# Kernel optimization log

Measured on AMD Instinct MI355X. Metric: run time of the kernel, lower is better.

Reference implementation:

```python
import jax, jax.numpy as jnp
from jax import lax
import numpy as np

D_MODEL = 1024
BATCH = 16
SEQ = 2048
DEPTH = 2

GRID_W = 64
CTX_LEN = 256
HEAD_DIM = 64
ROPE_THETA = 10000.0
NORM_EPS = 1e-6
Q_BLOCK = 128

A_HEADS = 8
A_KV_HEADS = 2
A_Q_W = A_HEADS * HEAD_DIM
A_KV_W = A_KV_HEADS * HEAD_DIM
B_HEADS = 8
B_Q_LORA = 384
B_KV_LORA = 256
B_NOPE = 64
B_ROPE = 32
B_V = 64
C_HEADS = 8
C_W = C_HEADS * HEAD_DIM
C_DECAY_LORA = 64
C_AAA_LORA = 64
C_GATE_LORA = 128
C_GN_EPS = 64e-5
D_HEADS = 8
D_W = D_HEADS * HEAD_DIM
NA_ROWS = 8
NA_COLS = 16

N_BRANCH = 4
BRANCH_W = 512
D_FF = 4 * D_MODEL

A_IN = A_Q_W + 2 * A_KV_W
B_IN = B_Q_LORA + B_KV_LORA + B_ROPE
C_IN = 3 * C_W + 2 * C_DECAY_LORA + 2 * C_AAA_LORA + C_GATE_LORA
D_IN = 3 * D_W
GATE_IN = N_BRANCH * D_MODEL
N_IN = A_IN + B_IN + C_IN + D_IN + GATE_IN


def _split(p, widths):
    cuts = [int(v) for v in np.cumsum(widths)[:-1]]
    return jnp.split(p, cuts, axis=-1)


def rms_norm(x, g):
    xf = x.astype(jnp.float32)
    y = xf * lax.rsqrt(jnp.mean(xf * xf, axis=-1, keepdims=True) + NORM_EPS)
    return (y * g.astype(jnp.float32)).astype(x.dtype)


def modulate(h, shift, scale):
    return h * (1 + scale) + shift


def _rope_1d(x, pos):
    half = x.shape[-1] // 2
    inv = ROPE_THETA ** (-jnp.arange(half, dtype=jnp.float32) / half)
    ang = pos.astype(jnp.float32)[:, None] * inv[None, :]
    cos = jnp.cos(ang)[None, :, None, :]
    sin = jnp.sin(ang)[None, :, None, :]
    xf = x.astype(jnp.float32)
    x1, x2 = xf[..., :half], xf[..., half:]
    return jnp.concatenate([x1 * cos - x2 * sin, x1 * sin + x2 * cos], -1).astype(x.dtype)


def rope_2d(x, rows, cols):
    h = x.shape[-1] // 2
    return jnp.concatenate([_rope_1d(x[..., :h], rows), _rope_1d(x[..., h:], cols)], -1)


def block_attention(q, k, v):
    b, tq, hk, g, d = q.shape
    nb = tq // Q_BLOCK
    kf = k.astype(jnp.float32)
    vf = v.astype(jnp.float32)
    qb = jnp.moveaxis(q.reshape(b, nb, Q_BLOCK, hk, g, d), 1, 0)
    scale = d ** -0.5

    def one_block(qi):
        s = jnp.einsum('bqkgd,bskd->bkgqs', qi.astype(jnp.float32), kf) * scale
        p = jax.nn.softmax(s, axis=-1)
        return jnp.einsum('bkgqs,bskd->bqkgd', p, vf)

    o = lax.map(one_block, qb)
    return jnp.moveaxis(o, 0, 1).reshape(b, tq, hk * g * v.shape[-1]).astype(q.dtype)


def _gqa_heads(p, q_gain, k_gain, rows, cols):
    b, t, _ = p.shape
    q, k, v = _split(p, (A_Q_W, A_KV_W, A_KV_W))
    q = rms_norm(q.reshape(b, t, A_HEADS, HEAD_DIM), q_gain)
    k = rms_norm(k.reshape(b, t, A_KV_HEADS, HEAD_DIM), k_gain)
    v = v.reshape(b, t, A_KV_HEADS, HEAD_DIM)
    if rows is not None:
        q = rope_2d(q, rows, cols)
        k = rope_2d(k, rows, cols)
    return q.reshape(b, t, A_KV_HEADS, A_HEADS // A_KV_HEADS, HEAD_DIM), k, v


def gqa_mixer(p_lat, p_ctx, q_gain, k_gain, rows, cols, with_ctx):
    ql, kl, vl = _gqa_heads(p_lat, q_gain, k_gain, rows, cols)
    qc, kc, vc = _gqa_heads(p_ctx, q_gain, k_gain, None, None)
    o_lat = block_attention(ql, jnp.concatenate([kc, kl], 1), jnp.concatenate([vc, vl], 1))
    o_ctx = block_attention(qc, kc, vc) if with_ctx else None
    return o_lat, o_ctx


def _mla_heads(p, q_gain, kv_gain, w_q_up, w_kv_up, rows, cols):
    b, t, _ = p.shape
    cq, ckv, kr = _split(p, (B_Q_LORA, B_KV_LORA, B_ROPE))
    q = (rms_norm(cq, q_gain) @ w_q_up).reshape(b, t, B_HEADS, B_NOPE + B_ROPE)
    kv = (rms_norm(ckv, kv_gain) @ w_kv_up).reshape(b, t, B_HEADS, B_NOPE + B_V)
    q_nope, q_rope = q[..., :B_NOPE], q[..., B_NOPE:]
    k_nope, v = kv[..., :B_NOPE], kv[..., B_NOPE:]
    k_rope = kr.reshape(b, t, 1, B_ROPE)
    if rows is not None:
        q_rope = rope_2d(q_rope, rows, cols)
        k_rope = rope_2d(k_rope, rows, cols)
    k = jnp.concatenate([k_nope, jnp.broadcast_to(k_rope, (b, t, B_HEADS, B_ROPE))], -1)
    q = jnp.concatenate([q_nope, q_rope], -1)
    return q[:, :, :, None, :], k, v


def mla_mixer(p_lat, p_ctx, q_gain, kv_gain, w_q_up, w_kv_up, rows, cols, with_ctx):
    ql, kl, vl = _mla_heads(p_lat, q_gain, kv_gain, w_q_up, w_kv_up, rows, cols)
    qc, kc, vc = _mla_heads(p_ctx, q_gain, kv_gain, w_q_up, w_kv_up, None, None)
    o_lat = block_attention(ql, jnp.concatenate([kc, kl], 1), jnp.concatenate([vc, vl], 1))
    o_ctx = block_attention(qc, kc, vc) if with_ctx else None
    return o_lat, o_ctx


def _rwkv_prepare(z, mu, w0, w_decay, a0, w_aaa, w_gate, k_k, k_a):
    f = lambda t: t.astype(jnp.float32)
    b, t, _ = z.shape
    zf = f(z)
    zp = jnp.pad(zf, ((0, 0), (1, 1), (0, 0)))
    zf = zf + (0.5 * (zp[:, :-2] + zp[:, 2:]) - zf) * f(mu)
    r, k, v, w_lo_f, w_lo_b, a_lo_f, a_lo_b, g_lo = _split(
        zf, (C_W, C_W, C_W, C_DECAY_LORA, C_DECAY_LORA, C_AAA_LORA, C_AAA_LORA, C_GATE_LORA))
    heads = lambda u: u.reshape(b, t, C_HEADS, HEAD_DIM)
    kk = heads(k * f(k_k))
    kk = kk / jnp.maximum(jnp.sqrt(jnp.sum(kk * kk, -1, keepdims=True)), 1e-12)
    decays, aas, ks = [], [], []
    for d, (w_lo, a_lo) in enumerate(((w_lo_f, a_lo_f), (w_lo_b, a_lo_b))):
        logw = -jax.nn.softplus(-(f(w0[d]) + jnp.tanh(w_lo) @ f(w_decay[d]))) - 0.5
        decays.append(heads(jnp.exp(-jnp.exp(logw))))
        a = jax.nn.sigmoid(f(a0[d]) + a_lo @ f(w_aaa[d]))
        aas.append(heads(a))
        ks.append(heads(k * (1 + (a - 1) * f(k_a))))
    g = jax.nn.sigmoid(g_lo) @ f(w_gate)
    return heads(r), heads(v), kk, ks, decays, aas, g


def _wkv_scan(r, w, k, v, kk, a, s0, reverse):
    def step(S, inp):
        r_t, w_t, k_t, v_t, kk_t, a_t = inp
        sa = jnp.einsum('bhvk,bhk->bhv', S, kk_t)
        S = (S * w_t[:, :, None, :] - sa[..., None] * (kk_t * a_t)[:, :, None, :]
             + v_t[..., None] * k_t[:, :, None, :])
        return S, jnp.einsum('bhvk,bhk->bhv', S, r_t)
    xs = tuple(jnp.moveaxis(u, 1, 0) for u in (r, w, k, v, kk, a))
    S, ys = lax.scan(step, s0, xs, reverse=reverse)
    return jnp.moveaxis(ys, 0, 1), S


def _rwkv_out(y, r, v, ks, g, r_k, gn_w, gn_b, dtype):
    b, t = y.shape[:2]
    mean = jnp.mean(y, -1, keepdims=True)
    var = jnp.mean(jnp.square(y - mean), -1, keepdims=True)
    yn = ((y - mean) * lax.rsqrt(var + C_GN_EPS)).reshape(b, t, C_W)
    yn = yn * gn_w.astype(jnp.float32) + gn_b.astype(jnp.float32)
    bonus = jnp.sum(r * (ks[0] + ks[1]) * r_k.astype(jnp.float32), -1, keepdims=True) * v
    return ((yn + bonus.reshape(b, t, C_W)) * g).astype(dtype)


def rwkv_mixer(z_lat, z_ctx, mu, w0, w_decay, a0, w_aaa, w_gate, k_k, k_a, r_k, gn_w, gn_b, with_ctx):
    rl, vl, kkl, ksl, wl, al, gl = _rwkv_prepare(z_lat, mu, w0, w_decay, a0, w_aaa, w_gate, k_k, k_a)
    rc, vc, kkc, ksc, wc, ac, gc = _rwkv_prepare(z_ctx, mu, w0, w_decay, a0, w_aaa, w_gate, k_k, k_a)
    s0 = jnp.zeros((z_lat.shape[0], C_HEADS, HEAD_DIM, HEAD_DIM), jnp.float32)
    y_lat, y_ctx = [], []
    for d in range(2):
        rev = d == 1
        yc, s_ctx = _wkv_scan(rc, wc[d], ksc[d], vc, kkc, ac[d], s0, rev)
        yl, _ = _wkv_scan(rl, wl[d], ksl[d], vl, kkl, al[d], s_ctx, rev)
        y_lat.append(yl)
        y_ctx.append(yc)
    o_lat = _rwkv_out(y_lat[0] + y_lat[1], rl, vl, ksl, gl, r_k, gn_w, gn_b, z_lat.dtype)
    o_ctx = _rwkv_out(y_ctx[0] + y_ctx[1], rc, vc, ksc, gc, r_k, gn_w, gn_b, z_ctx.dtype) if with_ctx else None
    return o_lat, o_ctx


def _heads(u, h):
    b, n, _ = u.shape
    return u.reshape(b, n, h, -1)


def nat_mixer(p_lat, p_ctx, rel_bias, with_ctx):
    ql, kl, vl = [_heads(u, D_HEADS) for u in _split(p_lat, (D_W, D_W, D_W))]
    qc, kc, vc = [_heads(u, D_HEADS) for u in _split(p_ctx, (D_W, D_W, D_W))]
    b, s, h, d = ql.shape
    n_rows = s // GRID_W
    kr = min(NA_ROWS, n_rows)
    n_nb = kr * NA_COLS
    scale = d ** -0.5
    kcf, vcf = kc.astype(jnp.float32), vc.astype(jnp.float32)
    qg = jnp.moveaxis(ql.reshape(b, n_rows, GRID_W, h, d), 1, 0)
    kg = kl.astype(jnp.float32).reshape(b, n_rows, GRID_W, h, d)
    vg = vl.astype(jnp.float32).reshape(b, n_rows, GRID_W, h, d)
    col = jnp.arange(GRID_W)
    col_idx = jnp.clip(col - NA_COLS // 2, 0, GRID_W - NA_COLS)[:, None] + jnp.arange(NA_COLS)[None, :]
    dcol = col_idx - col[:, None] + (NA_COLS - 1)

    def one_row(args):
        r, q_r = args
        q_r = q_r.astype(jnp.float32)
        r0 = jnp.clip(r - kr // 2, 0, n_rows - kr)
        k_nb = lax.dynamic_slice_in_dim(kg, r0, kr, axis=1)[:, :, col_idx]
        v_nb = lax.dynamic_slice_in_dim(vg, r0, kr, axis=1)[:, :, col_idx]
        drow = r0 + jnp.arange(kr) - r + (NA_ROWS - 1)
        bias = rel_bias[:, drow[None, :, None], dcol[:, None, :]].astype(jnp.float32)
        s_nb = (jnp.einsum('bqhd,brqjhd->bhqrj', q_r, k_nb) * scale + bias[None]).reshape(b, h, GRID_W, n_nb)
        s_cx = jnp.einsum('bqhd,bchd->bhqc', q_r, kcf) * scale
        pr = jax.nn.softmax(jnp.concatenate([s_nb, s_cx], -1), axis=-1)
        p_nb = pr[..., :n_nb].reshape(b, h, GRID_W, kr, NA_COLS)
        return (jnp.einsum('bhqrj,brqjhd->bqhd', p_nb, v_nb)
                + jnp.einsum('bhqc,bchd->bqhd', pr[..., n_nb:], vcf))

    o = lax.map(one_row, (jnp.arange(n_rows), qg))
    o_lat = jnp.moveaxis(o, 0, 1).reshape(b, s, h * d).astype(p_lat.dtype)
    o_ctx = block_attention(qc[:, :, :, None, :], kc, vc) if with_ctx else None
    return o_lat, o_ctx


def _merge(outs, gate_logits, w_branch, w_out):
    b, t, _ = gate_logits.shape
    gates = jax.nn.sigmoid(gate_logits).reshape(b, t, N_BRANCH, D_MODEL)
    y = gates[:, :, 0] * (outs[0] @ w_branch[0])
    for i in range(1, N_BRANCH):
        y = y + gates[:, :, i] * (outs[i] @ w_branch[i])
    return y @ w_out


def _mlp(h, w1, w2):
    return jnp.square(jax.nn.relu(h @ w1)) @ w2


def _layer(x, xc, rows, cols, mod_lat, mod_ctx, lp, last):
    sh1, sc1, gt1, sh2, sc2, gt2 = jnp.split(mod_lat, 6, axis=-1)
    csh1, csc1, cgt1, csh2, csc2, cgt2 = jnp.split(mod_ctx, 6, axis=-1)
    with_ctx = not last
    p_l = modulate(rms_norm(x, lp['g_norm1']), sh1, sc1) @ lp['w_in']
    p_c = modulate(rms_norm(xc, lp['g_norm1']), csh1, csc1) @ lp['w_in']
    a_l, b_l, c_l, d_l, g_l = _split(p_l, (A_IN, B_IN, C_IN, D_IN, GATE_IN))
    a_c, b_c, c_c, d_c, g_c = _split(p_c, (A_IN, B_IN, C_IN, D_IN, GATE_IN))
    oa = gqa_mixer(a_l, a_c, lp['a_q_gain'], lp['a_k_gain'], rows, cols, with_ctx)
    ob = mla_mixer(b_l, b_c, lp['b_q_gain'], lp['b_kv_gain'], lp['b_w_q_up'], lp['b_w_kv_up'], rows, cols, with_ctx)
    oc = rwkv_mixer(c_l, c_c, lp['c_mu'], lp['c_w0'], lp['c_w_decay'], lp['c_a0'], lp['c_w_aaa'], lp['c_w_gate'],
                    lp['c_k_k'], lp['c_k_a'], lp['c_r_k'], lp['c_gn_w'], lp['c_gn_b'], with_ctx)
    od = nat_mixer(d_l, d_c, lp['d_rel_bias'], with_ctx)
    x = x + gt1 * _merge((oa[0], ob[0], oc[0], od[0]), g_l, lp['w_branch'], lp['w_out'])
    x = x + gt2 * _mlp(modulate(rms_norm(x, lp['g_norm2']), sh2, sc2), lp['w_mlp1'], lp['w_mlp2'])
    if last:
        return x, None
    xc = xc + cgt1 * _merge((oa[1], ob[1], oc[1], od[1]), g_c, lp['w_branch'], lp['w_out'])
    xc = xc + cgt2 * _mlp(modulate(rms_norm(xc, lp['g_norm2']), csh2, csc2), lp['w_mlp1'], lp['w_mlp2'])
    return x, xc


def setup_inputs(seed: int = 0) -> dict:
    key = jax.random.key(seed)
    keys = iter(jax.random.split(key, 48))
    L, D = DEPTH, D_MODEL

    def nrm(shape, std):
        return std * jax.random.normal(next(keys), shape, jnp.float32)

    def gain(shape):
        return 1.0 + 0.05 * jax.random.normal(next(keys), shape, jnp.float32)

    return {
        'x': nrm((BATCH, SEQ, D), 1.0),
        'c': nrm((BATCH, D), 1.0),
        'ctx': nrm((BATCH, CTX_LEN, D), 1.0),
        'c_ctx': nrm((D,), 1.0),
        'w_ada': nrm((L, D, 6 * D), 0.5 * D ** -0.5),
        'b_ada': nrm((L, 6 * D), 0.02),
        'g_norm1': gain((L, D)),
        'g_norm2': gain((L, D)),
        'w_in': nrm((L, D, N_IN), D ** -0.5),
        'a_q_gain': gain((L, HEAD_DIM)),
        'a_k_gain': gain((L, HEAD_DIM)),
        'b_q_gain': gain((L, B_Q_LORA)),
        'b_kv_gain': gain((L, B_KV_LORA)),
        'b_w_q_up': nrm((L, B_Q_LORA, B_HEADS * (B_NOPE + B_ROPE)), B_Q_LORA ** -0.5),
        'b_w_kv_up': nrm((L, B_KV_LORA, B_HEADS * (B_NOPE + B_V)), B_KV_LORA ** -0.5),
        'c_mu': jax.random.uniform(next(keys), (L, C_IN), jnp.float32),
        'c_w0': jax.random.uniform(next(keys), (L, 2, C_W), jnp.float32, minval=-6.0, maxval=-1.0),
        'c_w_decay': nrm((L, 2, C_DECAY_LORA, C_W), 0.1),
        'c_a0': nrm((L, 2, C_W), 0.5),
        'c_w_aaa': nrm((L, 2, C_AAA_LORA, C_W), 0.5 * C_AAA_LORA ** -0.5),
        'c_w_gate': nrm((L, C_GATE_LORA, C_W), C_GATE_LORA ** -0.5),
        'c_k_k': 0.85 + nrm((L, C_W), 0.05),
        'c_k_a': gain((L, C_W)),
        'c_r_k': nrm((L, C_HEADS, HEAD_DIM), 0.1),
        'c_gn_w': gain((L, C_W)),
        'c_gn_b': nrm((L, C_W), 0.02),
        'd_rel_bias': nrm((L, D_HEADS, 2 * NA_ROWS - 1, 2 * NA_COLS - 1), 0.2),
        'w_branch': nrm((L, N_BRANCH, BRANCH_W, D), BRANCH_W ** -0.5),
        'w_out': nrm((L, D, D), D ** -0.5),
        'w_mlp1': nrm((L, D, D_FF), D ** -0.5),
        'w_mlp2': nrm((L, D_FF, D), D_FF ** -0.5),
        'g_final': gain((D,)),
    }


def reference(x, c, ctx, c_ctx, w_ada, b_ada, g_norm1, g_norm2, w_in, a_q_gain, a_k_gain, b_q_gain, b_kv_gain,
              b_w_q_up, b_w_kv_up, c_mu, c_w0, c_w_decay, c_a0, c_w_aaa, c_w_gate, c_k_k, c_k_a, c_r_k,
              c_gn_w, c_gn_b, d_rel_bias, w_branch, w_out, w_mlp1, w_mlp2, g_final):
    s = x.shape[1]
    t = jnp.arange(s)
    rows = t // GRID_W
    cols = t % GRID_W
    xc = ctx
    for l in range(DEPTH):
        mod_lat = (jax.nn.silu(c) @ w_ada[l] + b_ada[l])[:, None, :]
        mod_ctx = (jax.nn.silu(c_ctx) @ w_ada[l] + b_ada[l])[None, None, :]
        lp = dict(g_norm1=g_norm1[l], g_norm2=g_norm2[l], w_in=w_in[l],
                  a_q_gain=a_q_gain[l], a_k_gain=a_k_gain[l],
                  b_q_gain=b_q_gain[l], b_kv_gain=b_kv_gain[l], b_w_q_up=b_w_q_up[l], b_w_kv_up=b_w_kv_up[l],
                  c_mu=c_mu[l], c_w0=c_w0[l], c_w_decay=c_w_decay[l], c_a0=c_a0[l], c_w_aaa=c_w_aaa[l],
                  c_w_gate=c_w_gate[l], c_k_k=c_k_k[l], c_k_a=c_k_a[l], c_r_k=c_r_k[l],
                  c_gn_w=c_gn_w[l], c_gn_b=c_gn_b[l], d_rel_bias=d_rel_bias[l],
                  w_branch=w_branch[l], w_out=w_out[l], w_mlp1=w_mlp1[l], w_mlp2=w_mlp2[l])
        x, xc = _layer(x, xc, rows, cols, mod_lat, mod_ctx, lp, l == DEPTH - 1)
    return rms_norm(x, g_final)
```

## Files before the change

### kernel.hip

```cpp
#include <hip/hip_runtime.h>
#include <hip/hip_cooperative_groups.h>
#include <stdint.h>
#include <cstdio>
namespace cg = cooperative_groups;

typedef unsigned short u16;
typedef __attribute__((ext_vector_type(8))) short bf16x8;
typedef __attribute__((ext_vector_type(4))) float f32x4;
typedef __attribute__((ext_vector_type(2))) float v2f;
#define DI __device__ __forceinline__

constexpr int SMEM_BYTES = 73728;
constexpr int SMEM_DYN = SMEM_BYTES + 64;
constexpr int DM = 1024, TL = 2304;
constexpr int BC = 8, NCHUNK = 2, TC = BC * TL;
constexpr int NP = 4992;
constexpr int PA_Q = 0, PA_K = 512, PA_V = 640, PB_CQ = 768, PB_CKV = 1152, PB_KR = 1408;
constexpr int PC_R = 1440, PC_K = 1952, PC_V = 2464, PC_WLO = 2976, PC_ALO = 3104, PC_GLO = 3232;
constexpr int PD_Q = 3360, PD_K = 3872, PD_V = 4384;
constexpr int O_A = 0, O_B = 768, O_C = 1440, O_D = 3360;

constexpr int W_IN = 0, W_G = 5111808, W_QUP = 9306112, W_KVUP = 9601024, W_GATE = 9863168, W_DEC = 9928704,
              W_AAA = 9994240, W_BR = 10059776, W_OUT = 12156928, W_1 = 13205504, W_2 = 17399808, W_TOTAL = 21594112;

constexpr size_t OFF_MOD = 0;
constexpr size_t OFF_CTR = 835584;
constexpr size_t OFF_BAR = 851968;
constexpr size_t OFF_ROPE = 1048576;
constexpr size_t OFF_W = 2097152;
constexpr size_t OFF_H = OFF_W + (size_t)2 * W_TOTAL * 2;
constexpr size_t OFF_P = OFF_H + (size_t)TC * 1024 * 2;
constexpr size_t OFF_KA = OFF_P + (size_t)TC * NP * 2;
constexpr size_t OFF_VTA = OFF_KA + (size_t)BC * 2 * TL * 64 * 2;
constexpr size_t OFF_QB = OFF_VTA + (size_t)BC * 2 * TL * 64 * 2;
constexpr size_t OFF_KB = OFF_QB + (size_t)TC * 768 * 2;
constexpr size_t OFF_VTB = OFF_KB + (size_t)TC * 768 * 2;
constexpr size_t OFF_VTD = OFF_VTB + (size_t)TC * 512 * 2;
constexpr size_t OFF_GL = OFF_VTD + (size_t)TC * 512 * 2;
constexpr size_t OFF_G = OFF_GL + (size_t)TC * 128 * 2;
constexpr size_t OFF_YF = OFF_G + (size_t)TC * 512 * 2;
constexpr size_t OFF_YB = OFF_YF + (size_t)TC * 512 * 2;
constexpr size_t OFF_BON = OFF_YB + (size_t)TC * 512 * 2;
constexpr size_t OFF_XC = OFF_BON + (size_t)TC * 16 * 4;
constexpr size_t OFF_END = OFF_XC + (size_t)BC * 256 * 1024 * 4;
constexpr size_t OFF_YM = OFF_QB;

struct Params {
  const float* in[32];
  float* out;
  unsigned char* ws;
};

DI u16 f2bf(float f) { uint32_t u = __float_as_uint(f); u += 0x7fffu + ((u >> 16) & 1u); return (u16)(u >> 16); }
DI float bf2f(u16 h) { return __uint_as_float(((uint32_t)h) << 16); }
DI uint32_t pack2(float a, float b) { return (uint32_t)f2bf(a) | ((uint32_t)f2bf(b) << 16); }
DI float lo2f(uint32_t u) { return __uint_as_float(u << 16); }
DI float hi2f(uint32_t u) { return __uint_as_float(u & 0xffff0000u); }
DI float dpp_f(float v, const int ctrl_is_unused) { return v; }
#define DPP_ADD(v, ctrl) ((v) + __int_as_float(__builtin_amdgcn_update_dpp(0, __float_as_int(v), (ctrl), 0xF, 0xF, true)))
DI float row8_sum(float v) {
  v = DPP_ADD(v, 0xB1); v = DPP_ADD(v, 0x4E); v = DPP_ADD(v, 0x141);
  return v;
}
DI float row16_sum(float v) {
  v = DPP_ADD(v, 0xB1); v = DPP_ADD(v, 0x4E); v = DPP_ADD(v, 0x141); v = DPP_ADD(v, 0x140);
  return v;
}
DI float xq_sum(float v) {
  auto r = __builtin_amdgcn_permlane16_swap(__float_as_uint(v), __float_as_uint(v), false, false);
  v = __uint_as_float(r[0]) + __uint_as_float(r[1]);
  auto r2 = __builtin_amdgcn_permlane32_swap(__float_as_uint(v), __float_as_uint(v), false, false);
  return __uint_as_float(r2[0]) + __uint_as_float(r2[1]);
}
DI float xq_max(float v) {
  auto r = __builtin_amdgcn_permlane16_swap(__float_as_uint(v), __float_as_uint(v), false, false);
  v = fmaxf(__uint_as_float(r[0]), __uint_as_float(r[1]));
  auto r2 = __builtin_amdgcn_permlane32_swap(__float_as_uint(v), __float_as_uint(v), false, false);
  return fmaxf(__uint_as_float(r2[0]), __uint_as_float(r2[1]));
}
DI float wave_sum(float v) { return xq_sum(row16_sum(v)); }
DI float quad_sum(float v) {
  v += __int_as_float(__builtin_amdgcn_update_dpp(0, __float_as_int(v), 0xB1, 0xF, 0xF, true));
  v += __int_as_float(__builtin_amdgcn_update_dpp(0, __float_as_int(v), 0x4E, 0xF, 0xF, true));
  return v;
}
DI int otid() { int t = threadIdx.x; asm volatile("" : "+v"(t)); return t; }
DI float sigmoidf_(float x) { return 1.f / (1.f + __expf(-x)); }

DI float* x1_row(const Params& p, int chunk, int row) {
  int bl = row / TL, j = row - bl * TL;
  if (j < 256) return (float*)(p.ws + OFF_XC) + ((size_t)(bl * 256 + j)) * DM;
  return p.out + ((size_t)((chunk * BC + bl) * 2048 + (j - 256))) * DM;
}
DI const float* xin_row(const Params& p, int chunk, int row) {
  int bl = row / TL, j = row - bl * TL;
  int b = chunk * BC + bl;
  if (j < 256) return p.in[2] + ((size_t)(b * 256 + j)) * DM;
  return p.in[0] + ((size_t)(b * 2048 + (j - 256))) * DM;
}
DI int mod_row(int chunk, int row) {
  int bl = row / TL, j = row - bl * TL;
  return (j < 256) ? 16 : (chunk * BC + bl);
}

__constant__ int CONVTAB[16][8] = {
  {8, 1024 * 8992, 0, 1024, 8992, 0, 4896, W_IN},
  {8, 1024 * 8992, 0, 1024, 8992, 4896, 4096, W_G},
  {13, 384 * 768, 0, 384, 768, 0, 768, W_QUP},
  {14, 256 * 1024, 0, 256, 1024, 0, 1024, W_KVUP},
  {20, 128 * 512, 0, 128, 512, 0, 512, W_GATE},
  {17, 2 * 64 * 512, 0, 64, 512, 0, 512, W_DEC},
  {17, 2 * 64 * 512, 64 * 512, 64, 512, 0, 512, W_DEC + 512 * 64},
  {19, 2 * 64 * 512, 0, 64, 512, 0, 512, W_AAA},
  {19, 2 * 64 * 512, 64 * 512, 64, 512, 0, 512, W_AAA + 512 * 64},
  {27, 4 * 512 * 1024, 0, 512, 1024, 0, 1024, W_BR},
  {27, 4 * 512 * 1024, 512 * 1024, 512, 1024, 0, 1024, W_BR + 1024 * 512},
  {27, 4 * 512 * 1024, 2 * 512 * 1024, 512, 1024, 0, 1024, W_BR + 2 * 1024 * 512},
  {27, 4 * 512 * 1024, 3 * 512 * 1024, 512, 1024, 0, 1024, W_BR + 3 * 1024 * 512},
  {28, 1024 * 1024, 0, 1024, 1024, 0, 1024, W_OUT},
  {29, 1024 * 4096, 0, 1024, 4096, 0, 4096, W_1},
  {30, 4096 * 1024, 0, 4096, 1024, 0, 1024, W_2},
};
constexpr int CONV_TILES_PER_LAYER = 1232 + 1024 + 72 + 64 + 16 + 8 + 8 + 8 + 8 + 128 * 4 + 256 + 1024 + 1024;

__device__ void conv_tile(const float* __restrict__ src, int ld, int k0, int n0, int ncols, u16* __restrict__ dst, int K,
                          float* tile, const int tid) {
  {
    const int c4 = (tid & 15) * 4;
#pragma unroll
    for (int i = 0; i < 4; ++i) {
      int r = (tid >> 4) + 16 * i;
      float4 v = make_float4(0.f, 0.f, 0.f, 0.f);
      if (n0 + c4 < ncols) v = *(const float4*)(src + (size_t)(k0 + r) * ld + n0 + c4);
      tile[r * 65 + c4 + 0] = v.x; tile[r * 65 + c4 + 1] = v.y; tile[r * 65 + c4 + 2] = v.z; tile[r * 65 + c4 + 3] = v.w;
    }
  }
  __syncthreads();
  {
    const int n = tid >> 2, kc = (tid & 3) * 16;
    if (n0 + n < ncols) {
      uint32_t w[8];
#pragma unroll
      for (int i = 0; i < 8; ++i) w[i] = pack2(tile[(kc + 2 * i) * 65 + n], tile[(kc + 2 * i + 1) * 65 + n]);
      uint4* d = (uint4*)(dst + (size_t)(n0 + n) * K + k0 + kc);
      d[0] = make_uint4(w[0], w[1], w[2], w[3]);
      d[1] = make_uint4(w[4], w[5], w[6], w[7]);
    }
  }
  __syncthreads();
}

__device__ void phase0(const Params& p, unsigned char* smem) {
  float* fsm = (float*)smem;
  const int tid = otid();
  const int n_conv = 2 * CONV_TILES_PER_LAYER;
  const int n_pad = 2 * 48;
  const int n_ada = 2 * 16 * 24;
  const int total = n_conv + n_pad + n_ada + 1;
  u16* wbase = (u16*)(p.ws + OFF_W);
  for (int it = blockIdx.x; it < total; it += gridDim.x) {
    if (it < n_conv) {
      int l = it / CONV_TILES_PER_LAYER, r = it - l * CONV_TILES_PER_LAYER;
      int job = 0;
      for (; job < 16; ++job) {
        int nt = (CONVTAB[job][3] >> 6) * ((CONVTAB[job][6] + 63) >> 6);
        if (r < nt) break;
        r -= nt;
      }
      const int K = CONVTAB[job][3], ld = CONVTAB[job][4], col0 = CONVTAB[job][5], ncols = CONVTAB[job][6];
      const int nkt = K >> 6;
      const int kt = r % nkt, ntile = r / nkt;
      const float* src = p.in[CONVTAB[job][0]] + (size_t)l * CONVTAB[job][1] + CONVTAB[job][2] + col0;
      u16* dst = wbase + (size_t)l * W_TOTAL + CONVTAB[job][7];
      conv_tile(src, ld, kt * 64, ntile * 64, ncols, dst, K, fsm, tid);
    } else if (it < n_conv + n_pad) {
      int r = it - n_conv;
      int l = r / 48, q = r - l * 48;
      u16* dst = wbase + (size_t)l * W_TOTAL + W_IN + (size_t)(4896 + q * 2) * 1024;
      *(uint4*)(dst + tid * 8) = make_uint4(0, 0, 0, 0);
    } else if (it < n_conv + n_pad + n_ada) {
      int r = it - n_conv - n_pad;
      int l = r / 384; r -= l * 384;
      int kc = r / 24, nb = r - kc * 24;
      for (int idx = tid; idx < 17 * 64; idx += 256) {
        int rr = idx >> 6, k = idx & 63;
        float cv = (rr < 16) ? p.in[1][rr * 1024 + kc * 64 + k] : p.in[3][kc * 64 + k];
        fsm[idx] = cv / (1.f + expf(-cv));
      }
      __syncthreads();
      const int n = nb * 256 + tid;
      float acc[17];
#pragma unroll
      for (int i = 0; i < 17; ++i) acc[i] = 0.f;
      const float* wp = p.in[4] + ((size_t)l * 1024 + kc * 64) * 6144 + n;
#pragma unroll 4
      for (int k = 0; k < 64; ++k) {
        float w = wp[(size_t)k * 6144];
#pragma unroll
        for (int i = 0; i < 17; ++i) acc[i] += fsm[i * 64 + k] * w;
      }
      float bias = (kc == 0) ? p.in[5][l * 6144 + n] : 0.f;
      float* mod = (float*)(p.ws + OFF_MOD);
#pragma unroll
      for (int i = 0; i < 17; ++i) atomicAdd(&mod[(size_t)(l * 17 + i) * 6144 + n], acc[i] + bias);
      __syncthreads();
    } else {
      float* ra = (float*)(p.ws + OFF_ROPE);
      float* rb = ra + 64 * 16 * 2;
      for (int idx = tid; idx < 64 * 16; idx += 256) {
        int pos = idx >> 4, i = idx & 15;
        float inv = powf(10000.f, -(float)i / 16.f);
        float ang = (float)pos * inv;
        ra[idx * 2] = cosf(ang); ra[idx * 2 + 1] = sinf(ang);
      }
      for (int idx = tid; idx < 64 * 8; idx += 256) {
        int pos = idx >> 3, i = idx & 7;
        float inv = powf(10000.f, -(float)i / 8.f);
        float ang = (float)pos * inv;
        rb[idx * 2] = cosf(ang); rb[idx * 2 + 1] = sinf(ang);
      }
    }
  }
}

__device__ void phase_norm(const Params& p, int chunk, int l, int which, bool latonly) {
  const int tid = otid();
  const int lane = tid & 63, wave = tid >> 6;
  const float* g = p.in[which == 0 ? 6 : 7] + l * 1024;
  const float* mod = (const float*)(p.ws + OFF_MOD) + (size_t)l * 17 * 6144;
  u16* H = (u16*)(p.ws + OFF_H);
  for (int row = blockIdx.x * 4 + wave; row < TC; row += gridDim.x * 4) {
    int j = row % TL;
    if (latonly && j < 256) continue;
    const float* src = (which == 0 && l == 0) ? xin_row(p, chunk, row) : (const float*)x1_row(p, chunk, row);
    const float* mr = mod + (size_t)mod_row(chunk, row) * 6144 + which * 3072;
    float4 v[4];
    float ss = 0.f;
#pragma unroll
    for (int i = 0; i < 4; ++i) {
      v[i] = *(const float4*)(src + i * 256 + lane * 4);
      ss += v[i].x * v[i].x + v[i].y * v[i].y + v[i].z * v[i].z + v[i].w * v[i].w;
    }
    ss = wave_sum(ss);
    float rs = rsqrtf(ss * (1.f / 1024.f) + 1e-6f);
#pragma unroll
    for (int i = 0; i < 4; ++i) {
      int c = i * 256 + lane * 4;
      float4 gg = *(const float4*)(g + c);
      float4 sh = *(const float4*)(mr + c);
      float4 sc = *(const float4*)(mr + 1024 + c);
      float a0 = v[i].x * rs * gg.x * (1.f + sc.x) + sh.x;
      float a1 = v[i].y * rs * gg.y * (1.f + sc.y) + sh.y;
      float a2 = v[i].z * rs * gg.z * (1.f + sc.z) + sh.z;
      float a3 = v[i].w * rs * gg.w * (1.f + sc.w) + sh.w;
      *(uint2*)(H + (size_t)row * 1024 + c) = make_uint2(pack2(a0, a1), pack2(a2, a3));
    }
  }
}

__device__ void phase_final(const Params& p, int chunk) {
  const int tid = otid();
  const int lane = tid & 63, wave = tid >> 6;
  const float* g = p.in[31];
  for (int r = blockIdx.x * 4 + wave; r < BC * 2048; r += gridDim.x * 4) {
    float* px = p.out + ((size_t)chunk * BC * 2048 + r) * DM;
    float4 v[4];
    float ss = 0.f;
#pragma unroll
    for (int i = 0; i < 4; ++i) {
      v[i] = *(const float4*)(px + i * 256 + lane * 4);
      ss += v[i].x * v[i].x + v[i].y * v[i].y + v[i].z * v[i].z + v[i].w * v[i].w;
    }
    ss = wave_sum(ss);
    float rs = rsqrtf(ss * (1.f / 1024.f) + 1e-6f);
#pragma unroll
    for (int i = 0; i < 4; ++i) {
      int c = i * 256 + lane * 4;
      float4 gg = *(const float4*)(g + c);
      *(float4*)(px + c) = make_float4(v[i].x * rs * gg.x, v[i].y * rs * gg.y, v[i].z * rs * gg.z, v[i].w * rs * gg.w);
    }
  }
}

#define GEMM_WAIT_VM(n) asm volatile("s_waitcnt vmcnt(" #n ")" ::: "memory")
DI void raw_barrier() { asm volatile("s_waitcnt lgkmcnt(0)" ::: "memory"); __builtin_amdgcn_s_barrier(); }
template <int MI, int NI, bool TR>
DI void gemm_dma(const u16* __restrict__ A, int lda, const u16* __restrict__ Bt, int ldb, int K, f32x4 (&acc)[MI][NI],
                 unsigned char* smem, const int tid) {
  constexpr int BM = 32 * MI, BN = 32 * NI;
  constexpr int SB = (BM + BN) * 64;
  constexpr int NS = (73728 / SB) >= 4 ? 4 : 3;
  constexpr int LA = BM / 64, LB = BN / 64, LPT = LA + LB;
  static_assert(LPT == 3 || LPT == 4 || LPT == 6, "unexpected tile");
  const int lane = tid & 63, wave = tid >> 6, l15 = lane & 15, quad = lane >> 4;
  const int wm = wave >> 1, wn = wave & 1;
  const int drow = tid >> 2;
  const int g4 = (0x1230 >> (((drow >> 2) & 3) * 4)) & 3;
  const int dc = (tid & 3) ^ g4;
  const u16* Asrc = A + (size_t)drow * lda + dc * 8;
  const u16* Bsrc = Bt + (size_t)drow * ldb + dc * 8;
  unsigned char* dstw = smem + (tid & ~63) * 16;
  auto issue = [&](int kt, int buf) {
    const int ko = kt * 32;
#pragma unroll
    for (int j = 0; j < LA; ++j)
      __builtin_amdgcn_global_load_lds((const unsigned*)(Asrc + (size_t)(j * 64) * lda + ko), (unsigned*)(dstw + buf * SB + j * 4096), 16, 0, 0);
#pragma unroll
    for (int j = 0; j < LB; ++j)
      __builtin_amdgcn_global_load_lds((const unsigned*)(Bsrc + (size_t)(j * 64) * ldb + ko), (unsigned*)(dstw + buf * SB + (LA + j) * 4096), 16, 0, 0);
  };
  const int rg4 = (0x1230 >> ((l15 >> 2) * 4)) & 3;
  const int aoff = (wm * 16 * MI + l15) * 64 + ((quad ^ rg4) * 16);
  const int boff = BM * 64 + (wn * 16 * NI + l15) * 64 + ((quad ^ rg4) * 16);
  const int nk = K >> 5;
  GEMM_WAIT_VM(0);
#pragma unroll
  for (int s_ = 0; s_ < NS - 1; ++s_)
    if (s_ < nk) issue(s_, s_);
  int buf = 0;
  for (int kt = 0; kt < nk; ++kt) {
    const int rem = nk - 1 - kt;
    if (NS == 4) {
      if (rem >= 2) { if (LPT == 3) GEMM_WAIT_VM(6); else if (LPT == 4) GEMM_WAIT_VM(8); else GEMM_WAIT_VM(12); }
      else if (rem == 1) { if (LPT == 3) GEMM_WAIT_VM(3); else if (LPT == 4) GEMM_WAIT_VM(4); else GEMM_WAIT_VM(6); }
      else GEMM_WAIT_VM(0);
    } else {
      if (rem >= 1) { if (LPT == 3) GEMM_WAIT_VM(3); else if (LPT == 4) GEMM_WAIT_VM(4); else GEMM_WAIT_VM(6); }
      else GEMM_WAIT_VM(0);
    }
    raw_barrier();
    if (kt + NS - 1 < nk) { int nb = buf + NS - 1; if (nb >= NS) nb -= NS; issue(kt + NS - 1, nb); }
    const unsigned char* st = smem + buf * SB;
    bf16x8 af[MI], bfr[NI];
#pragma unroll
    for (int mi = 0; mi < MI; ++mi) af[mi] = *(const bf16x8*)(st + aoff + mi * 1024);
#pragma unroll
    for (int ni = 0; ni < NI; ++ni) bfr[ni] = *(const bf16x8*)(st + boff + ni * 1024);
#pragma unroll
    for (int mi = 0; mi < MI; ++mi)
#pragma unroll
      for (int ni = 0; ni < NI; ++ni)
        acc[mi][ni] = TR ? __builtin_amdgcn_mfma_f32_16x16x32_bf16(bfr[ni], af[mi], acc[mi][ni], 0, 0, 0)
                         : __builtin_amdgcn_mfma_f32_16x16x32_bf16(af[mi], bfr[ni], acc[mi][ni], 0, 0, 0);
    if (++buf == NS) buf = 0;
  }
  raw_barrier();
}

DI bool tile_map(int t, int nMg, int nNt, bool latonly, int MT, int& mt, int& nt) {
  int x = t & 7, rest = t >> 3;
  int ni = rest & 7, q = rest >> 3;
  int mg = q % nMg, ng = q / nMg;
  nt = ng * 8 + ni;
  if (nt >= nNt) return false;
  int mti = mg * 8 + x;
  if (MT == 128) mt = latonly ? ((mti >> 4) * 18 + 2 + (mti & 15)) : mti;
  else mt = latonly ? ((mti >> 3) * 9 + 1 + (mti & 7)) : mti;
  return true;
}

template <int MI, int NI, bool TR, class Epi>
__device__ void gemm_phase(const u16* A, int lda, const u16* Bt, int K, int N, bool latonly, Epi epi, unsigned char* smem) {
  constexpr int BM = 32 * MI, BN = 32 * NI;
  const int nMg = (BM == 128) ? (latonly ? 16 : 18) : (latonly ? 8 : 9);
  const int nNt = N / BN;
  const int total = 64 * nMg * ((nNt + 7) >> 3);
  const int tid = otid();
  const int lane = tid & 63, wave = tid >> 6, l15 = lane & 15, quad = lane >> 4;
  const int wm = wave >> 1, wn = wave & 1;
  for (int t = blockIdx.x; t < total; t += gridDim.x) {
    int mt, nt;
    if (!tile_map(t, nMg, nNt, latonly, BM, mt, nt)) continue;
    const int m0 = mt * BM, n0 = nt * BN;
    f32x4 acc[MI][NI];
#pragma unroll
    for (int mi = 0; mi < MI; ++mi)
#pragma unroll
      for (int ni = 0; ni < NI; ++ni) acc[mi][ni] = (f32x4){0.f, 0.f, 0.f, 0.f};
    gemm_dma<MI, NI, TR>(A + (size_t)m0 * lda, lda, Bt + (size_t)n0 * K, K, K, acc, smem, tid);
#pragma unroll
    for (int mi = 0; mi < MI; ++mi)
#pragma unroll
      for (int ni = 0; ni < NI; ++ni) {
        if (TR) epi(m0 + wm * 16 * MI + mi * 16 + l15, n0 + wn * 16 * NI + ni * 16 + quad * 4, acc[mi][ni]);
        else epi(m0 + wm * 16 * MI + mi * 16 + quad * 4, n0 + wn * 16 * NI + ni * 16 + l15, acc[mi][ni]);
      }
  }
}

struct EpiStore {
  u16* C; int ldc;
  DI void operator()(int r, int c0, f32x4 v) const {
    *(uint2*)(C + (size_t)r * ldc + c0) = make_uint2(pack2(v[0], v[1]), pack2(v[2], v[3]));
  }
};
struct EpiKV {
  u16* KB; u16* VtB;
  DI void operator()(int r0, int c, f32x4 v) const {
    int bl = r0 / TL, j0 = r0 - bl * TL;
    int head = c >> 7, w = c & 127;
    if (w < 64) {
#pragma unroll
      for (int j = 0; j < 4; ++j) KB[((size_t)(bl * 8 + head) * TL + j0 + j) * 96 + w] = f2bf(v[j]);
    } else {
      *(uint2*)(VtB + ((size_t)(bl * 8 + head) * 64 + (w - 64)) * TL + j0) = make_uint2(pack2(v[0], v[1]), pack2(v[2], v[3]));
    }
  }
};
struct EpiRelu2 {
  u16* C;
  DI void operator()(int r, int c0, f32x4 v) const {
    float t0 = fmaxf(v[0], 0.f), t1 = fmaxf(v[1], 0.f), t2 = fmaxf(v[2], 0.f), t3 = fmaxf(v[3], 0.f);
    *(uint2*)(C + (size_t)r * 4096 + c0) = make_uint2(pack2(t0 * t0, t1 * t1), pack2(t2 * t2, t3 * t3));
  }
};
struct EpiResid {
  Params p; int chunk; const float* mod; int gofs; bool from_input;
  DI void operator()(int r, int c0, f32x4 v) const {
    const float4 gt = *(const float4*)(mod + (size_t)mod_row(chunk, r) * 6144 + gofs + c0);
    float* dst = x1_row(p, chunk, r) + c0;
    const float4 xin = from_input ? *(const float4*)(xin_row(p, chunk, r) + c0) : *(const float4*)dst;
    *(float4*)dst = make_float4(xin.x + gt.x * v[0], xin.y + gt.y * v[1], xin.z + gt.z * v[2], xin.w + gt.w * v[3]);
  }
};

__device__ void phase_merge(const Params& p, int l, bool latonly, unsigned char* smem) {
  const u16* H = (const u16*)(p.ws + OFF_H);
  const u16* P = (const u16*)(p.ws + OFF_P);
  const u16* W = (const u16*)(p.ws + OFF_W) + (size_t)l * W_TOTAL;
  u16* YM = (u16*)(p.ws + OFF_YM);
  const int nMg = latonly ? 16 : 18;
  const int nNt = 16;
  const int total = 64 * nMg * 2;
  const int tid = otid();
  const int lane = tid & 63, wave = tid >> 6, l15 = lane & 15, quad = lane >> 4;
  const int wm = wave >> 1, wn = wave & 1;
  for (int t = blockIdx.x; t < total; t += gridDim.x) {
    int mt, nt;
    if (!tile_map(t, nMg, nNt, latonly, 128, mt, nt)) continue;
    const int m0 = mt * 128, n0 = nt * 64;
    f32x4 y[4][2];
#pragma unroll
    for (int mi = 0; mi < 4; ++mi)
#pragma unroll
      for (int ni = 0; ni < 2; ++ni) y[mi][ni] = (f32x4){0.f, 0.f, 0.f, 0.f};
    for (int i = 0; i < 4; ++i) {
      const int ocol = (i == 0) ? O_A : (i == 1) ? O_B : (i == 2) ? O_C : O_D;
      f32x4 g[4][2], b[4][2];
#pragma unroll
      for (int mi = 0; mi < 4; ++mi)
#pragma unroll
        for (int ni = 0; ni < 2; ++ni) { g[mi][ni] = (f32x4){0.f, 0.f, 0.f, 0.f}; b[mi][ni] = (f32x4){0.f, 0.f, 0.f, 0.f}; }
      gemm_dma<4, 2, true>(H + (size_t)m0 * 1024, 1024, W + W_G + (size_t)(i * 1024 + n0) * 1024, 1024, 1024, g, smem, tid);
      gemm_dma<4, 2, true>(P + (size_t)m0 * NP + ocol, NP, W + W_BR + (size_t)(i * 1024 + n0) * 512, 512, 512, b, smem, tid);
#pragma unroll
      for (int mi = 0; mi < 4; ++mi)
#pragma unroll
        for (int ni = 0; ni < 2; ++ni)
#pragma unroll
          for (int j = 0; j < 4; ++j) y[mi][ni][j] += sigmoidf_(g[mi][ni][j]) * b[mi][ni][j];
    }
#pragma unroll
    for (int mi = 0; mi < 4; ++mi)
#pragma unroll
      for (int ni = 0; ni < 2; ++ni)
        *(uint2*)(YM + (size_t)(m0 + wm * 64 + mi * 16 + l15) * 1024 + n0 + wn * 32 + ni * 16 + quad * 4) =
            make_uint2(pack2(y[mi][ni][0], y[mi][ni][1]), pack2(y[mi][ni][2], y[mi][ni][3]));
  }
}

__device__ void transpose64(const u16* __restrict__ src, int lds_, u16* __restrict__ dst, int ldd, u16* tile, const int tid) {
  {
    const int r = tid >> 2, c = (tid & 3) * 16;
    uint4 a = *(const uint4*)(src + (size_t)r * lds_ + c);
    uint4 b = *(const uint4*)(src + (size_t)r * lds_ + c + 8);
    uint32_t* t32 = (uint32_t*)(tile + r * 66 + c);
    t32[0] = a.x; t32[1] = a.y; t32[2] = a.z; t32[3] = a.w; t32[4] = b.x; t32[5] = b.y; t32[6] = b.z; t32[7] = b.w;
  }
  __syncthreads();
  {
    const int d = tid >> 2, tc = (tid & 3) * 16;
    uint32_t w[8];
#pragma unroll
    for (int i = 0; i < 8; ++i) w[i] = (uint32_t)tile[(tc + 2 * i) * 66 + d] | ((uint32_t)tile[(tc + 2 * i + 1) * 66 + d] << 16);
    uint4* o = (uint4*)(dst + (size_t)d * ldd + tc);
    o[0] = make_uint4(w[0], w[1], w[2], w[3]);
    o[1] = make_uint4(w[4], w[5], w[6], w[7]);
  }
  __syncthreads();
}

__device__ void phase_prep(const Params& p, int l, u16* sm) {
  const int tid = otid();
  const int lane = tid & 63, wave = tid >> 6;
  u16* P = (u16*)(p.ws + OFF_P);
  u16* KA = (u16*)(p.ws + OFF_KA);
  u16* VtA = (u16*)(p.ws + OFF_VTA);
  u16* KB = (u16*)(p.ws + OFF_KB);
  u16* VtD = (u16*)(p.ws + OFF_VTD);
  u16* GL = (u16*)(p.ws + OFF_GL);
  const float* ropeA = (const float*)(p.ws + OFF_ROPE);
  const float* ropeB = ropeA + 64 * 16 * 2;
  const float aqg = p.in[9][l * 64 + lane], akg = p.in[10][l * 64 + lane];
  const float* bqg = p.in[11] + l * 384;
  const float* bkvg = p.in[12] + l * 256;
  const float* mu = p.in[15] + l * 1920;
  for (int tok = blockIdx.x * 4 + wave; tok < TC; tok += gridDim.x * 4) {
    const int bl = tok / TL, j = tok - bl * TL;
    const bool islat = j >= 256;
    const int jj = j - 256;
    const int grow = (jj >> 6) & 31, gcol = jj & 63;
    u16* pr = P + (size_t)tok * NP;
    float ca = 1.f, sa = 0.f;
    if (islat) {
      int pos = (lane < 32) ? grow : gcol;
      ca = ropeA[(pos * 16 + (lane & 15)) * 2];
      sa = ropeA[(pos * 16 + (lane & 15)) * 2 + 1];
    }
    for (int h = 0; h < 10; ++h) {
      float x = bf2f(pr[h * 64 + lane]);
      float ss = wave_sum(x * x);
      float y = x * rsqrtf(ss * (1.f / 64.f) + 1e-6f) * (h < 8 ? aqg : akg);
      float yp = __shfl_xor(y, 16);
      float o = ((lane & 16) == 0) ? (y * ca - yp * sa) : (yp * sa + y * ca);
      if (h < 8) pr[h * 64 + lane] = f2bf(o);
      else KA[((size_t)(bl * 2 + (h - 8)) * TL + j) * 64 + lane] = f2bf(o);
    }
    {
      float x[6], ss = 0.f;
#pragma unroll
      for (int i = 0; i < 6; ++i) { x[i] = bf2f(pr[PB_CQ + lane + 64 * i]); ss += x[i] * x[i]; }
      ss = wave_sum(ss);
      float rs = rsqrtf(ss * (1.f / 384.f) + 1e-6f);
#pragma unroll
      for (int i = 0; i < 6; ++i) pr[PB_CQ + lane + 64 * i] = f2bf(x[i] * rs * bqg[lane + 64 * i]);
    }
    {
      float x[4], ss = 0.f;
#pragma unroll
      for (int i = 0; i < 4; ++i) { x[i] = bf2f(pr[PB_CKV + lane + 64 * i]); ss += x[i] * x[i]; }
      ss = wave_sum(ss);
      float rs = rsqrtf(ss * (1.f / 256.f) + 1e-6f);
#pragma unroll
      for (int i = 0; i < 4; ++i) pr[PB_CKV + lane + 64 * i] = f2bf(x[i] * rs * bkvg[lane + 64 * i]);
    }
    {
      float x = bf2f(pr[PB_KR + (lane & 31)]);
      float xp = __shfl_xor(x, 8);
      float o = x;
      if (islat) {
        int pos = ((lane & 31) < 16) ? grow : gcol;
        float c = ropeB[(pos * 8 + (lane & 7)) * 2], s = ropeB[(pos * 8 + (lane & 7)) * 2 + 1];
        o = ((lane & 8) == 0) ? (x * c - xp * s) : (xp * s + x * c);
      }
      if (lane < 32) {
        u16 ob = f2bf(o);
#pragma unroll
        for (int h = 0; h < 8; ++h) KB[((size_t)(bl * 8 + h) * TL + j) * 96 + 64 + lane] = ob;
      }
    }
    {
      const bool hasp = islat ? (jj > 0) : (j > 0);
      const bool hasn = islat ? (jj < 2047) : (j < 255);
#pragma unroll
      for (int i = 0; i < 2; ++i) {
        int c = lane + 64 * i;
        float cur = bf2f(pr[PC_GLO + c]);
        float pv = hasp ? bf2f(pr[PC_GLO + c - NP]) : 0.f;
        float nv = hasn ? bf2f(pr[PC_GLO + c + NP]) : 0.f;
        float z = cur + (0.5f * (pv + nv) - cur) * mu[1792 + c];
        GL[(size_t)tok * 128 + c] = f2bf(sigmoidf_(z));
      }
    }
  }
  for (int it = blockIdx.x; it < (TC / 64) * 10; it += gridDim.x) {
    int tg = it / 10, hh = it - tg * 10;
    int tok0 = tg * 64, bl = tok0 / TL, j0 = tok0 - bl * TL;
    if (hh < 2) transpose64(P + (size_t)tok0 * NP + PA_V + hh * 64, NP, VtA + ((size_t)(bl * 2 + hh) * 64) * TL + j0, TL, sm, tid);
    else transpose64(P + (size_t)tok0 * NP + PD_V + (hh - 2) * 64, NP, VtD + ((size_t)(bl * 8 + hh - 2) * 64) * TL + j0, TL, sm, tid);
  }
}

template <int DQK, int NQ, int MODE>
__device__ void flash_item(const u16* __restrict__ Qp, int ldq, const u16* __restrict__ Kp, int ldk, const u16* __restrict__ Vtp,
                           int ntiles, u16* __restrict__ Op, int ldo, float scale, bool ropeq, int qtok0,
                           const float* __restrict__ ropeB, int nat_r, const float* __restrict__ bias_g, u16* sm, const int tid) {
  constexpr int KS = DQK / 32;
  constexpr int KROW = DQK + 8;
  constexpr int KCH = (64 * DQK / 8) / 256;
  constexpr int DCH = DQK / 8;
  u16* sK = sm;
  u16* sV = sm + 2 * 64 * KROW;
  float* sBias = (float*)(sm + 2 * 64 * KROW + 2 * 64 * 72);
  const int lane = tid & 63, wave = tid >> 6, l15 = lane & 15, quad = lane >> 4;
  const float L2E = 1.4426950408889634f;
  int r0 = 0;
  if (MODE == 1) {
    r0 = min(max(nat_r - 4, 0), 24);
    for (int i = tid; i < 15 * 31; i += 256) sBias[i] = bias_g[i];
  }
  bf16x8 qf[NQ][KS];
#pragma unroll
  for (int qi = 0; qi < NQ; ++qi) {
    const int row = wave * 16 * NQ + qi * 16 + l15;
#pragma unroll
    for (int ks = 0; ks < KS; ++ks) qf[qi][ks] = *(const bf16x8*)(Qp + (size_t)row * ldq + ks * 32 + quad * 8);
    if (DQK == 96 && ropeq) {
      bf16x8 own = qf[qi][KS - 1];
      bf16x8 par = *(const bf16x8*)(Qp + (size_t)row * ldq + 64 + (quad ^ 1) * 8);
      const int qt = qtok0 + row;
      const int pos = (quad < 2) ? ((qt >> 6) & 31) : (qt & 63);
      bf16x8 res;
#pragma unroll
      for (int i = 0; i < 8; ++i) {
        float c = ropeB[(pos * 8 + i) * 2], s = ropeB[(pos * 8 + i) * 2 + 1];
        float xo = bf2f((u16)own[i]), xp = bf2f((u16)par[i]);
        float o = ((quad & 1) == 0) ? (xo * c - xp * s) : (xp * s + xo * c);
        res[i] = (short)f2bf(o);
      }
      qf[qi][KS - 1] = res;
    }
  }
  auto koff = [&](int t) -> int { return (MODE == 1) ? ((t < 8) ? (256 + (r0 + t) * 64) : ((t - 8) * 64)) : t * 64; };
  uint4 rk[KCH], rv[2];
  auto gload = [&](int t) {
    const int ko = koff(t);
#pragma unroll
    for (int i = 0; i < KCH; ++i) {
      int id = tid + 256 * i;
      int row = id / DCH, c = id - row * DCH;
      rk[i] = *(const uint4*)(Kp + (size_t)(ko + row) * ldk + c * 8);
    }
#pragma unroll
    for (int i = 0; i < 2; ++i) {
      int id = tid + 256 * i;
      int d = id >> 3, c = id & 7;
      rv[i] = *(const uint4*)(Vtp + (size_t)d * TL + ko + c * 8);
    }
  };
  auto sstore = [&](int buf) {
#pragma unroll
    for (int i = 0; i < KCH; ++i) {
      int id = tid + 256 * i;
      int row = id / DCH, c = id - row * DCH;
      *(uint4*)(sK + buf * 64 * KROW + row * KROW + c * 8) = rk[i];
    }
#pragma unroll
    for (int i = 0; i < 2; ++i) {
      int id = tid + 256 * i;
      int d = id >> 3, c = id & 7;
      *(uint4*)(sV + buf * 64 * 72 + d * 72 + c * 8) = rv[i];
    }
  };
  f32x4 o[4][NQ];
  float m[NQ], lsum[NQ];
#pragma unroll
  for (int qi = 0; qi < NQ; ++qi) {
    m[qi] = -INFINITY; lsum[qi] = 0.f;
#pragma unroll
    for (int dt = 0; dt < 4; ++dt) o[dt][qi] = (f32x4){0.f, 0.f, 0.f, 0.f};
  }
  gload(0);
  sstore(0);
  __syncthreads();
  const int qc = wave * 16 + l15;
  const int st = min(max(qc - 8, 0), 48);
  for (int t = 0; t < ntiles; ++t) {
    const int cur = t & 1;
    if (t + 1 < ntiles) gload(t + 1);
    const u16* k_s = sK + cur * 64 * KROW;
    const u16* v_s = sV + cur * 64 * 72;
    f32x4 s[4][NQ];
#pragma unroll
    for (int kt = 0; kt < 4; ++kt) {
#pragma unroll
      for (int qi = 0; qi < NQ; ++qi) s[kt][qi] = (f32x4){0.f, 0.f, 0.f, 0.f};
#pragma unroll
      for (int ks = 0; ks < KS; ++ks) {
        bf16x8 kf = *(const bf16x8*)(k_s + (kt * 16 + l15) * KROW + ks * 32 + quad * 8);
#pragma unroll
        for (int qi = 0; qi < NQ; ++qi) s[kt][qi] = __builtin_amdgcn_mfma_f32_16x16x32_bf16(kf, qf[qi][ks], s[kt][qi], 0, 0, 0);
      }
    }
    if (MODE == 1 && t < 8) {
      const int drow = r0 + t - nat_r + 7;
#pragma unroll
      for (int kt = 0; kt < 4; ++kt)
#pragma unroll
        for (int j = 0; j < 4; ++j) {
          int kc = kt * 16 + quad * 4 + j;
          bool valid = (kc >= st) && (kc < st + 16);
          int bi = drow * 31 + (kc - qc + 15);
          bi = valid ? bi : 0;
          float bv = sBias[bi];
          s[kt][0][j] = valid ? (s[kt][0][j] * scale + bv) : -INFINITY;
        }
    } else {
#pragma unroll
      for (int kt = 0; kt < 4; ++kt)
#pragma unroll
        for (int qi = 0; qi < NQ; ++qi)
#pragma unroll
          for (int j = 0; j < 4; ++j) s[kt][qi][j] *= scale;
    }
    bf16x8 pb[NQ][2];
#pragma unroll
    for (int qi = 0; qi < NQ; ++qi) {
      float mx = -INFINITY;
#pragma unroll
      for (int kt = 0; kt < 4; ++kt)
#pragma unroll
        for (int j = 0; j < 4; ++j) mx = fmaxf(mx, s[kt][qi][j]);
      mx = xq_max(mx);
      const float mnew = fmaxf(m[qi], mx);
      const float alpha = __builtin_amdgcn_exp2f((m[qi] - mnew) * L2E);
      m[qi] = mnew;
      float ps = 0.f;
#pragma unroll
      for (int kt = 0; kt < 4; ++kt)
#pragma unroll
        for (int j = 0; j < 4; ++j) {
          float pv = __builtin_amdgcn_exp2f((s[kt][qi][j] - mnew) * L2E);
          s[kt][qi][j] = pv;
          ps += pv;
        }
      lsum[qi] = lsum[qi] * alpha + ps;
#pragma unroll
      for (int dt = 0; dt < 4; ++dt)
#pragma unroll
        for (int j = 0; j < 4; ++j) o[dt][qi][j] *= alpha;
#pragma unroll
      for (int kk = 0; kk < 2; ++kk) {
        bf16x8 b;
#pragma unroll
        for (int j = 0; j < 4; ++j) {
          b[j] = (short)f2bf(s[2 * kk][qi][j]);
          b[4 + j] = (short)f2bf(s[2 * kk + 1][qi][j]);
        }
        pb[qi][kk] = b;
      }
    }
#pragma unroll
    for (int kk = 0; kk < 2; ++kk)
#pragma unroll
      for (int dt = 0; dt < 4; ++dt) {
        uint2 va = *(const uint2*)(v_s + (dt * 16 + l15) * 72 + (2 * kk) * 16 + quad * 4);
        uint2 vb = *(const uint2*)(v_s + (dt * 16 + l15) * 72 + (2 * kk + 1) * 16 + quad * 4);
        uint4 vv = make_uint4(va.x, va.y, vb.x, vb.y);
        bf16x8 av = __builtin_bit_cast(bf16x8, vv);
#pragma unroll
        for (int qi = 0; qi < NQ; ++qi) o[dt][qi] = __builtin_amdgcn_mfma_f32_16x16x32_bf16(av, pb[qi][kk], o[dt][qi], 0, 0, 0);
      }
    if (t + 1 < ntiles) sstore(cur ^ 1);
    __syncthreads();
  }
#pragma unroll
  for (int qi = 0; qi < NQ; ++qi) {
    float l = xq_sum(lsum[qi]);
    const float inv = 1.f / l;
    const int row = wave * 16 * NQ + qi * 16 + l15;
#pragma unroll
    for (int dt = 0; dt < 4; ++dt)
      *(uint2*)(Op + (size_t)row * ldo + dt * 16 + quad * 4) =
          make_uint2(pack2(o[dt][qi][0] * inv, o[dt][qi][1] * inv), pack2(o[dt][qi][2] * inv, o[dt][qi][3] * inv));
  }
}

__device__ void scan_item(const Params& p, int l, int bl, int h, int dir, unsigned char* smem, const int tid) {
  float* R = (float*)smem;
  float* V = R + 2048;
  float* KK = V + 2048;
  float* KD = KK + 2048;
  float* W = KD + 2048;
  float* T1 = W + 2048;
  float* Y = T1 + 2048;
  float* BONW = Y + 2048;
  u16* XW = (u16*)(BONW + 128);
  u16* XA = XW + 32 * 72;
  const int lane = tid & 63, wave = tid >> 6, l15 = lane & 15, quad = lane >> 4;
  const u16* P = (const u16*)(p.ws + OFF_P);
  u16* Yd = (u16*)(p.ws + (dir ? OFF_YB : OFF_YF));
  float* BON = (float*)(p.ws + OFF_BON);
  const u16* Wl = (const u16*)(p.ws + OFF_W) + (size_t)l * W_TOTAL;
  const float* mu = p.in[15] + l * 1920;
  const int nn = wave * 16 + l15;
  const float w0 = p.in[16][(l * 2 + dir) * 512 + h * 64 + nn];
  const float a0 = p.in[18][(l * 2 + dir) * 512 + h * 64 + nn];
  const float ka = p.in[22][l * 512 + h * 64 + nn];
  const float rk = p.in[23][l * 512 + h * 64 + nn];
  bf16x8 wdec[2], waaa[2];
#pragma unroll
  for (int ks = 0; ks < 2; ++ks) {
    wdec[ks] = *(const bf16x8*)(Wl + W_DEC + ((size_t)dir * 512 + h * 64 + nn) * 64 + ks * 32 + quad * 8);
    waaa[ks] = *(const bf16x8*)(Wl + W_AAA + ((size_t)dir * 512 + h * 64 + nn) * 64 + ks * 32 + quad * 8);
  }
  const int st_t = tid >> 3, part = tid & 7, n0 = part * 8;
  const int rl = lane >> 2, sl = lane & 3, srow = wave * 16 + rl;
  v2f S2[8];
#pragma unroll
  for (int i = 0; i < 8; ++i) S2[i] = (v2f){0.f, 0.f};
  float* MU = (float*)(XA + 32 * 72);
  float* KKC = MU + 320;
  for (int i = tid; i < 384; i += 256) {
    int g = i >> 6, n = i & 63;
    float v;
    if (g == 0) v = mu[h * 64 + n];
    else if (g == 1) v = mu[1024 + h * 64 + n];
    else if (g == 2) v = mu[512 + h * 64 + n];
    else if (g == 3) v = mu[1536 + dir * 64 + n];
    else if (g == 4) v = mu[1664 + dir * 64 + n];
    else v = p.in[21][l * 512 + h * 64 + n];
    MU[i] = v;
  }
  uint4 raw[15];
  auto issue_raw = [&](int cidx) {
    const int seg = cidx >= 8;
    const int cc = seg ? cidx - 8 : cidx, nch = seg ? 64 : 8, len = seg ? 2048 : 256;
    const int tb = bl * TL + (seg ? 256 : 0);
    const int c = dir ? (nch - 1 - cc) : cc;
    const int pos = c * 32 + st_t;
    const bool hasp = pos > 0, hasn = pos < len - 1;
    const u16* rowp = P + (size_t)(tb + pos) * NP + n0;
    const int cols[5] = {PC_R + h * 64, PC_V + h * 64, PC_K + h * 64, PC_WLO + dir * 64, PC_ALO + dir * 64};
#pragma unroll
    for (int g = 0; g < 5; ++g) {
      raw[3 * g] = *(const uint4*)(rowp + cols[g]);
      raw[3 * g + 1] = make_uint4(0, 0, 0, 0);
      raw[3 * g + 2] = make_uint4(0, 0, 0, 0);
      if (hasp) raw[3 * g + 1] = *(const uint4*)(rowp + cols[g] - NP);
      if (hasn) raw[3 * g + 2] = *(const uint4*)(rowp + cols[g] + NP);
    }
  };
  issue_raw(0);
  __syncthreads();

  for (int cidx = 0; cidx < 72; ++cidx) {
    {
      const int seg = cidx >= 8;
      const int cc = seg ? cidx - 8 : cidx, nch = seg ? 64 : 8;
      const int tb = bl * TL + (seg ? 256 : 0);
      const int c = dir ? (nch - 1 - cc) : cc;
      const int pos0 = c * 32;
      {
#define SHIFT8(G, z)                                                                              \
  {                                                                                               \
    const uint4 c4 = raw[3 * (G)], p4 = raw[3 * (G) + 1], n4 = raw[3 * (G) + 2];                  \
    const float4 m0 = *(const float4*)(MU + (G)*64 + n0), m1 = *(const float4*)(MU + (G)*64 + n0 + 4); \
    const float mm[8] = {m0.x, m0.y, m0.z, m0.w, m1.x, m1.y, m1.z, m1.w};                          \
    const uint32_t cu[4] = {c4.x, c4.y, c4.z, c4.w}, pu[4] = {p4.x, p4.y, p4.z, p4.w}, nu[4] = {n4.x, n4.y, n4.z, n4.w}; \
    _Pragma("unroll") for (int i = 0; i < 4; ++i) {                                               \
      float c0 = lo2f(cu[i]), c1 = hi2f(cu[i]);                                                   \
      z[2 * i] = c0 + (0.5f * (lo2f(pu[i]) + lo2f(nu[i])) - c0) * mm[2 * i];                      \
      z[2 * i + 1] = c1 + (0.5f * (hi2f(pu[i]) + hi2f(nu[i])) - c1) * mm[2 * i + 1];              \
    }                                                                                             \
  }
        float z[8];
        SHIFT8(0, z);
        *(float4*)(R + st_t * 64 + n0) = make_float4(z[0], z[1], z[2], z[3]);
        *(float4*)(R + st_t * 64 + n0 + 4) = make_float4(z[4], z[5], z[6], z[7]);
        SHIFT8(1, z);
        *(float4*)(V + st_t * 64 + n0) = make_float4(z[0], z[1], z[2], z[3]);
        *(float4*)(V + st_t * 64 + n0 + 4) = make_float4(z[4], z[5], z[6], z[7]);
        SHIFT8(2, z);
        {
          const float4 k0 = *(const float4*)(KKC + n0), k1 = *(const float4*)(KKC + n0 + 4);
          const float kc[8] = {k0.x, k0.y, k0.z, k0.w, k1.x, k1.y, k1.z, k1.w};
          float q[8], ss = 0.f;
#pragma unroll
          for (int i = 0; i < 8; ++i) { q[i] = z[i] * kc[i]; ss += q[i] * q[i]; }
          *(float4*)(KD + st_t * 64 + n0) = make_float4(z[0], z[1], z[2], z[3]);
          *(float4*)(KD + st_t * 64 + n0 + 4) = make_float4(z[4], z[5], z[6], z[7]);
          ss = row8_sum(ss);
          const float inv = 1.f / fmaxf(sqrtf(ss), 1e-12f);
          *(float4*)(KK + st_t * 64 + n0) = make_float4(q[0] * inv, q[1] * inv, q[2] * inv, q[3] * inv);
          *(float4*)(KK + st_t * 64 + n0 + 4) = make_float4(q[4] * inv, q[5] * inv, q[6] * inv, q[7] * inv);
        }
        SHIFT8(3, z);
        {
          float th[8];
#pragma unroll
          for (int i = 0; i < 8; ++i) th[i] = 1.f - 2.f / (1.f + __expf(2.f * z[i]));
          *(uint4*)(XW + st_t * 72 + n0) = make_uint4(pack2(th[0], th[1]), pack2(th[2], th[3]), pack2(th[4], th[5]), pack2(th[6], th[7]));
        }
        SHIFT8(4, z);
        *(uint4*)(XA + st_t * 72 + n0) = make_uint4(pack2(z[0], z[1]), pack2(z[2], z[3]), pack2(z[4], z[5]), pack2(z[6], z[7]));
#undef SHIFT8
      }
      __syncthreads();
#pragma unroll
      for (int mt = 0; mt < 2; ++mt) {
        f32x4 aw = (f32x4){0.f, 0.f, 0.f, 0.f}, aa = (f32x4){0.f, 0.f, 0.f, 0.f};
#pragma unroll
        for (int ks = 0; ks < 2; ++ks) {
          bf16x8 xw = *(const bf16x8*)(XW + (mt * 16 + l15) * 72 + ks * 32 + quad * 8);
          bf16x8 xa = *(const bf16x8*)(XA + (mt * 16 + l15) * 72 + ks * 32 + quad * 8);
          aw = __builtin_amdgcn_mfma_f32_16x16x32_bf16(xw, wdec[ks], aw, 0, 0, 0);
          aa = __builtin_amdgcn_mfma_f32_16x16x32_bf16(xa, waaa[ks], aa, 0, 0, 0);
        }
#pragma unroll
        for (int j = 0; j < 4; ++j) {
          const int t = mt * 16 + quad * 4 + j;
          const float u = -(w0 + aw[j]);
          const float sp = (u > 20.f) ? u : __logf(1.f + __expf(u));
          const float wv = __expf(-__expf(-sp - 0.5f));
          const float av = 1.f / (1.f + __expf(-(a0 + aa[j])));
          W[t * 64 + nn] = wv;
          T1[t * 64 + nn] = KK[t * 64 + nn] * av;
          const float kd = KD[t * 64 + nn] * (1.f + (av - 1.f) * ka);
          KD[t * 64 + nn] = kd;
          const float bon = row16_sum(R[t * 64 + nn] * kd * rk);
          if (l15 == 0) BONW[wave * 32 + t] = bon;
        }
      }
      if (cidx + 1 < 72) issue_raw(cidx + 1);
      __syncthreads();
      {
        float4 nkk[4];
        float nvv;
        {
          const int i_ = dir ? 31 : 0;
#pragma unroll
          for (int q = 0; q < 4; ++q) nkk[q] = *(const float4*)(KK + i_ * 64 + sl * 16 + q * 4);
          nvv = V[i_ * 64 + srow];
        }
        for (int s = 0; s < 32; ++s) {
          const int i = dir ? (31 - s) : s;
          float4 t1[4], kd[4], w[4], r[4], kk[4];
#pragma unroll
          for (int q = 0; q < 4; ++q) {
            t1[q] = *(const float4*)(T1 + i * 64 + sl * 16 + q * 4);
            kd[q] = *(const float4*)(KD + i * 64 + sl * 16 + q * 4);
            w[q] = *(const float4*)(W + i * 64 + sl * 16 + q * 4);
            r[q] = *(const float4*)(R + i * 64 + sl * 16 + q * 4);
            kk[q] = nkk[q];
          }
          const float vv = nvv;
          v2f sa0 = (v2f){0.f, 0.f}, sa1 = (v2f){0.f, 0.f};
#pragma unroll
          for (int q = 0; q < 4; ++q) {
            sa0 += S2[2 * q] * (v2f){kk[q].x, kk[q].y};
            sa1 += S2[2 * q + 1] * (v2f){kk[q].z, kk[q].w};
          }
          if (s + 1 < 32) {
            const int i_ = dir ? (30 - s) : (s + 1);
#pragma unroll
            for (int q = 0; q < 4; ++q) nkk[q] = *(const float4*)(KK + i_ * 64 + sl * 16 + q * 4);
            nvv = V[i_ * 64 + srow];
          }
          sa0 += sa1;
          const float sa = quad_sum(sa0.x + sa0.y);
          const v2f vv2 = (v2f){vv, vv}, nsa = (v2f){-sa, -sa};
          v2f y0 = (v2f){0.f, 0.f}, y1 = (v2f){0.f, 0.f};
#pragma unroll
          for (int q = 0; q < 4; ++q) {
            v2f ta = vv2 * (v2f){kd[q].x, kd[q].y} + nsa * (v2f){t1[q].x, t1[q].y};
            v2f tb = vv2 * (v2f){kd[q].z, kd[q].w} + nsa * (v2f){t1[q].z, t1[q].w};
            S2[2 * q] = S2[2 * q] * (v2f){w[q].x, w[q].y} + ta;
            S2[2 * q + 1] = S2[2 * q + 1] * (v2f){w[q].z, w[q].w} + tb;
            y0 += S2[2 * q] * (v2f){r[q].x, r[q].y};
            y1 += S2[2 * q + 1] * (v2f){r[q].z, r[q].w};
          }
          y0 += y1;
          const float y = quad_sum(y0.x + y0.y);
          if (sl == 0) Y[i * 64 + srow] = y;
        }
      }
      __syncthreads();
      {
        const float* yp = Y + st_t * 64 + n0;
        const size_t tok = (size_t)(tb + pos0 + st_t);
        *(uint4*)(Yd + tok * 512 + h * 64 + n0) =
            make_uint4(pack2(yp[0], yp[1]), pack2(yp[2], yp[3]), pack2(yp[4], yp[5]), pack2(yp[6], yp[7]));
        if (part == 0) BON[tok * 16 + h * 2 + dir] = BONW[st_t] + BONW[32 + st_t] + BONW[64 + st_t] + BONW[96 + st_t];
      }
    }
  }
  __syncthreads();
}

__device__ void phase_mixers(const Params& p, int chunk, int l, bool with_ctx, int* counter, unsigned char* smem) {
  int& s_item = *(int*)(smem + SMEM_BYTES + 16);
  u16* sm = (u16*)smem;
  u16* P = (u16*)(p.ws + OFF_P);
  const u16* KA = (const u16*)(p.ws + OFF_KA);
  const u16* VtA = (const u16*)(p.ws + OFF_VTA);
  const u16* QB = (const u16*)(p.ws + OFF_QB);
  const u16* KB = (const u16*)(p.ws + OFF_KB);
  const u16* VtB = (const u16*)(p.ws + OFF_VTB);
  const u16* VtD = (const u16*)(p.ws + OFF_VTD);
  const float* ropeB = (const float*)(p.ws + OFF_ROPE) + 64 * 16 * 2;
  const int n_scan = BC * 8 * 2;
  const int n_al = BC * 8 * 16;
  const int n_nat = BC * 8 * 32;
  const int n_cx = BC * 8 * 2;
  const int total = n_scan + 2 * n_al + n_nat + (with_ctx ? 3 * n_cx : 0);
  const float scaleB = 0.10206207261596575f;
  while (true) {
    const int tid = otid();
    if (tid == 0) s_item = atomicAdd(counter, 1);
    __syncthreads();
    int it = s_item;
    __syncthreads();
    if (it >= total) break;
    if (it < n_scan) {
      int dir = it & 1, h = (it >> 1) & 7, bl = it >> 4;
      scan_item(p, l, bl, h, dir, smem, otid());
      continue;
    }
    it -= n_scan;
    int kind, h, bl, ntl;
    size_t tok0;
    bool rq = false;
    int qtok0 = 0, natr = 0;
    if (it < 2 * n_al) {
      kind = (it >= n_al) ? 1 : 0;
      int i2 = it - kind * n_al;
      int qt = i2 & 15; h = (i2 >> 4) & 7; bl = i2 >> 7;
      tok0 = (size_t)bl * TL + 256 + qt * 128; ntl = 36; rq = true; qtok0 = qt * 128;
    } else if (it < 2 * n_al + n_nat) {
      int i2 = it - 2 * n_al;
      kind = 3; natr = i2 & 31; h = (i2 >> 5) & 7; bl = i2 >> 8;
      tok0 = (size_t)bl * TL + 256 + natr * 64; ntl = 12;
    } else {
      int i2 = it - 2 * n_al - n_nat;
      kind = i2 / n_cx; i2 -= kind * n_cx;
      int qt = i2 & 1; h = (i2 >> 1) & 7; bl = i2 >> 4;
      tok0 = (size_t)bl * TL + qt * 128; ntl = 4;
    }
    if (kind == 1) {
      flash_item<96, 2, 0>(QB + tok0 * 768 + h * 96, 768, KB + (size_t)(bl * 8 + h) * TL * 96, 96, VtB + (size_t)(bl * 8 + h) * 64 * TL,
                           ntl, P + tok0 * NP + O_B + h * 64, NP, scaleB, rq, qtok0, ropeB, 0, nullptr, sm, otid());
    } else if (kind == 3) {
      u16* q = P + tok0 * NP + PD_Q + h * 64;
      flash_item<64, 1, 1>(q, NP, P + (size_t)bl * TL * NP + PD_K + h * 64, NP, VtD + (size_t)(bl * 8 + h) * 64 * TL, ntl, q, NP, 0.125f,
                           false, 0, ropeB, natr, p.in[26] + (size_t)(l * 8 + h) * 15 * 31, sm, otid());
    } else {
      u16* q = P + tok0 * NP + (kind == 0 ? PA_Q : PD_Q) + h * 64;
      const u16* kp = (kind == 0) ? (KA + (size_t)(bl * 2 + (h >> 2)) * TL * 64) : (P + (size_t)bl * TL * NP + PD_K + h * 64);
      const u16* vp = (kind == 0) ? (VtA + (size_t)(bl * 2 + (h >> 2)) * 64 * TL) : (VtD + (size_t)(bl * 8 + h) * 64 * TL);
      flash_item<64, 2, 0>(q, NP, kp, (kind == 0) ? 64 : NP, vp, ntl, q, NP, 0.125f, false, 0, ropeB, 0, nullptr, sm, otid());
    }
  }
}

__device__ void phase_cout(const Params& p, int l, bool latonly) {
  const int tid = otid();
  const int lane = tid & 63, wave = tid >> 6;
  u16* P = (u16*)(p.ws + OFF_P);
  const u16* YF = (const u16*)(p.ws + OFF_YF);
  const u16* YB = (const u16*)(p.ws + OFF_YB);
  const u16* G = (const u16*)(p.ws + OFF_G);
  const float* BON = (const float*)(p.ws + OFF_BON);
  const float* gnw = p.in[24] + l * 512;
  const float* gnb = p.in[25] + l * 512;
  const float* mu = p.in[15] + l * 1920 + 1024;
  for (int tok = blockIdx.x * 4 + wave; tok < TC; tok += gridDim.x * 4) {
    const int bl = tok / TL, j = tok - bl * TL;
    const bool islat = j >= 256;
    if (latonly && !islat) continue;
    const int jj = j - 256;
    const bool hasp = islat ? (jj > 0) : (j > 0);
    const bool hasn = islat ? (jj < 2047) : (j < 255);
    u16* pr = P + (size_t)tok * NP;
    for (int h = 0; h < 8; ++h) {
      const int col = h * 64 + lane;
      float y = bf2f(YF[(size_t)tok * 512 + col]) + bf2f(YB[(size_t)tok * 512 + col]);
      float mean = wave_sum(y) * (1.f / 64.f);
      float d = y - mean;
      float var = wave_sum(d * d) * (1.f / 64.f);
      float yn = d * rsqrtf(var + 64e-5f) * gnw[col] + gnb[col];
      float vc = bf2f(pr[PC_V + col]);
      float vp = hasp ? bf2f(pr[PC_V + col - NP]) : 0.f;
      float vn = hasn ? bf2f(pr[PC_V + col + NP]) : 0.f;
      float vs = vc + (0.5f * (vp + vn) - vc) * mu[col];
      float bon = BON[(size_t)tok * 16 + h * 2] + BON[(size_t)tok * 16 + h * 2 + 1];
      float oc = (yn + bon * vs) * bf2f(G[(size_t)tok * 512 + col]);
      pr[O_C + col] = f2bf(oc);
    }
  }
}

#ifndef PR_GEMM1
#define PR_GEMM1 0
#endif
#ifndef PR_MERGE
#define PR_MERGE 0
#endif
#ifndef PR_KIND
#define PR_KIND -1
#endif
__device__ void phase_probe(const Params& p, int l, int kind, unsigned char* smem) {
  u16* sm = (u16*)smem;
  u16* P = (u16*)(p.ws + OFF_P);
  u16* DUM = (u16*)(p.ws + OFF_YM);
  const float* ropeB = (const float*)(p.ws + OFF_ROPE) + 64 * 16 * 2;
  const int total = (kind == 0) ? 128 : (kind == 3 ? 2048 : 1024);
  for (int it = blockIdx.x; it < total; it += gridDim.x) {
    if (kind == 0) {
      int dir = it & 1, h = (it >> 1) & 7, bl = it >> 4;
      scan_item(p, l, bl, h, dir, smem, otid());
    } else if (kind == 1) {
      int qt = it & 15, h = (it >> 4) & 7, bl = it >> 7;
      size_t tok0 = (size_t)bl * TL + 256 + qt * 128;
      flash_item<64, 2, 0>(P + tok0 * NP + PA_Q + h * 64, NP, (const u16*)(p.ws + OFF_KA) + (size_t)(bl * 2 + (h >> 2)) * TL * 64, 64,
                           (const u16*)(p.ws + OFF_VTA) + (size_t)(bl * 2 + (h >> 2)) * 64 * TL, 36, DUM + tok0 * 1024 + h * 64, 1024,
                           0.125f, false, 0, ropeB, 0, nullptr, sm, otid());
    } else if (kind == 2) {
      int qt = it & 15, h = (it >> 4) & 7, bl = it >> 7;
      size_t tok0 = (size_t)bl * TL + 256 + qt * 128;
      flash_item<96, 2, 0>((const u16*)(p.ws + OFF_QB) + tok0 * 768 + h * 96, 768, (const u16*)(p.ws + OFF_KB) + (size_t)(bl * 8 + h) * TL * 96,
                           96, (const u16*)(p.ws + OFF_VTB) + (size_t)(bl * 8 + h) * 64 * TL, 36, P + tok0 * NP + O_B + h * 64, NP,
                           0.10206207261596575f, true, qt * 128, ropeB, 0, nullptr, sm, otid());
    } else {
      int r = it & 31, h = (it >> 5) & 7, bl = it >> 8;
      size_t tok0 = (size_t)bl * TL + 256 + r * 64;
      flash_item<64, 1, 1>(P + tok0 * NP + PD_Q + h * 64, NP, P + (size_t)bl * TL * NP + PD_K + h * 64, NP,
                           (const u16*)(p.ws + OFF_VTD) + (size_t)(bl * 8 + h) * 64 * TL, 12, DUM + tok0 * 1024 + h * 64, 1024, 0.125f,
                           false, 0, ropeB, r, p.in[26] + (size_t)(l * 8 + h) * 15 * 31, sm, otid());
    }
  }
}

#define XB_TMO      128
#define XB_XCNT(j)  (256  + 64 * (j))
#define XB_XSUB(j)  (1280 + 64 * (j))
#define XB_XGEN(j)  (2304 + 64 * (j))
#define XB_TOP      3328
#define XB_TOPGEN   3392
#define XCD_BAR_WORDS 3456
#define XB_SPIN_CAP (1u << 18)
#define LAS __attribute__((address_space(3)))
DI unsigned xb_ld(unsigned* p) { return __hip_atomic_load(p, __ATOMIC_RELAXED, __HIP_MEMORY_SCOPE_AGENT); }
DI unsigned xb_add(unsigned* p, unsigned v) { return __hip_atomic_fetch_add(p, v, __ATOMIC_RELAXED, __HIP_MEMORY_SCOPE_AGENT); }
DI unsigned xb_xcc_id() { return (unsigned)__builtin_amdgcn_s_getreg((3 << 11) | 20) & 0xFu; }
#define XB_SPIN(cond, bar) do { unsigned _sp = 0; while (cond) { __builtin_amdgcn_s_sleep(1); \
    if ((++_sp & 255u) == 0u) { if (xb_ld(&(bar)[XB_TMO])) break; if (_sp > XB_SPIN_CAP) { atomicAdd(&(bar)[XB_TMO], 1u); break; } } } } while (0)
struct XcdBarrier { unsigned* bar; unsigned x; volatile LAS unsigned* st; };
DI XcdBarrier xcd_barrier_post(unsigned* bar, volatile LAS unsigned* st) {
  XcdBarrier b; b.bar = bar; b.x = xb_xcc_id(); b.st = st;
  if (threadIdx.x == 0) (void)xb_add(&bar[XB_XCNT(b.x)], 1u);
  return b;
}
DI void xcd_barrier_complete(unsigned* bar, unsigned x, unsigned& nloc, unsigned& nx) {
  const unsigned G = gridDim.x * gridDim.y * gridDim.z;
  unsigned sum, cnt, mine, sp = 0u;
  for (;;) {
    sum = 0u; cnt = 0u; mine = 0u;
#pragma unroll
    for (unsigned j = 0; j < 16; ++j) { const unsigned c = xb_ld(&bar[XB_XCNT(j)]); sum += c; cnt += (c > 0u) ? 1u : 0u; mine = (j == x) ? c : mine; }
    if (sum == G) break;
    __builtin_amdgcn_s_sleep(1);
    if ((++sp & 255u) == 0u) { if (xb_ld(&bar[XB_TMO])) break; if (sp > XB_SPIN_CAP) { atomicAdd(&bar[XB_TMO], 1u); break; } }
  }
  nloc = mine > 0u ? mine : 1u; nx = cnt > 0u ? cnt : 1u;
}
DI void xcd_barrier(const XcdBarrier& b) {
  asm volatile("s_waitcnt vmcnt(0)" ::: "memory");
  __syncthreads();
  if (threadIdx.x == 0) {
    unsigned* bar = b.bar;
    __builtin_amdgcn_s_waitcnt(0);
    unsigned nloc = b.st[0], nx = b.st[1];
    if (nloc == 0u) { xcd_barrier_complete(bar, b.x, nloc, nx); b.st[0] = nloc; b.st[1] = nx; }
    const unsigned old = xb_add(&bar[XB_XSUB(b.x)], 1u);
    const unsigned gen = old / nloc;
    if (old + 1u == (gen + 1u) * nloc) {
      __builtin_amdgcn_fence(__ATOMIC_RELEASE, "agent");
      asm volatile("s_waitcnt vmcnt(0)" ::: "memory");
      const unsigned og = xb_add(&bar[XB_TOP], 1u);
      const unsigned tg = og / nx;
      if (og + 1u == (tg + 1u) * nx) xb_add(&bar[XB_TOPGEN], 1u);
      else XB_SPIN(xb_ld(&bar[XB_TOPGEN]) == tg, bar);
      __builtin_amdgcn_fence(__ATOMIC_ACQUIRE, "agent");
      xb_add(&bar[XB_XGEN(b.x)], 1u);
      asm volatile("s_waitcnt vmcnt(0)" ::: "memory");
    } else {
      XB_SPIN(xb_ld(&bar[XB_XGEN(b.x)]) == gen, bar);
      __builtin_amdgcn_fence(__ATOMIC_ACQUIRE, "agent");
      asm volatile("s_waitcnt vmcnt(0)" ::: "memory");
    }
  }
  __syncthreads();
}

__global__ void __launch_bounds__(256, 2) fwd_megakernel(Params p) {
  extern __shared__ __attribute__((aligned(16))) unsigned char smem[];
  cg::grid_group grid = cg::this_grid();
  u16* sm = (u16*)smem;
  unsigned* xb_words = (unsigned*)(smem + SMEM_BYTES);
  if (threadIdx.x < 4) xb_words[threadIdx.x] = 0u;
  __syncthreads();
  const XcdBarrier xb = xcd_barrier_post((unsigned*)(p.ws + OFF_BAR), (volatile LAS unsigned*)xb_words);
  phase0(p, smem);
  grid.sync();
  u16* H = (u16*)(p.ws + OFF_H);
  u16* P = (u16*)(p.ws + OFF_P);
  int* ctr = (int*)(p.ws + OFF_CTR);
  for (int chunk = 0; chunk < NCHUNK; ++chunk) {
    for (int l = 0; l < 2; ++l) {
      const bool last = (l == 1);
      const u16* W = (const u16*)(p.ws + OFF_W) + (size_t)l * W_TOTAL;
      const float* mod = (const float*)(p.ws + OFF_MOD) + (size_t)l * 17 * 6144;
      phase_norm(p, chunk, l, 0, false);
      xcd_barrier(xb);
      for (int rep = 0; rep <= PR_GEMM1; ++rep) {
        gemm_phase<8, 4, true>(H, 1024, W + W_IN, 1024, NP, false, EpiStore{P, NP}, smem);
        xcd_barrier(xb);
      }
      phase_prep(p, l, sm);
      xcd_barrier(xb);
      gemm_phase<4, 4, true>(P + PB_CQ, NP, W + W_QUP, 384, 768, false, EpiStore{(u16*)(p.ws + OFF_QB), 768}, smem);
      gemm_phase<4, 4, false>(P + PB_CKV, NP, W + W_KVUP, 256, 1024, false, EpiKV{(u16*)(p.ws + OFF_KB), (u16*)(p.ws + OFF_VTB)}, smem);
      gemm_phase<4, 4, true>((const u16*)(p.ws + OFF_GL), 128, W + W_GATE, 128, 512, false, EpiStore{(u16*)(p.ws + OFF_G), 512}, smem);
      xcd_barrier(xb);
      if (PR_KIND >= 0) {
        phase_probe(p, l, PR_KIND, smem);
        xcd_barrier(xb);
      }
      phase_mixers(p, chunk, l, !last, ctr + chunk * 2 + l, smem);
      xcd_barrier(xb);
      phase_cout(p, l, last);
      xcd_barrier(xb);
      for (int rep = 0; rep <= PR_MERGE; ++rep) {
        phase_merge(p, l, last, smem);
        xcd_barrier(xb);
      }
      gemm_phase<4, 4, true>((const u16*)(p.ws + OFF_YM), 1024, W + W_OUT, 1024, 1024, last, EpiResid{p, chunk, mod, 2048, l == 0}, smem);
      xcd_barrier(xb);
      phase_norm(p, chunk, l, 1, last);
      xcd_barrier(xb);
      gemm_phase<8, 4, true>(H, 1024, W + W_1, 1024, 4096, last, EpiRelu2{P}, smem);
      xcd_barrier(xb);
      gemm_phase<4, 4, true>(P, 4096, W + W_2, 4096, 1024, last, EpiResid{p, chunk, mod, 5120, false}, smem);
      xcd_barrier(xb);
    }
    phase_final(p, chunk);
    xcd_barrier(xb);
  }
}

extern "C" void kernel_launch(void* const* d_in, const int* in_sizes, int n_in, void* d_out, int out_size, void* d_ws,
                              size_t ws_size, hipStream_t stream) {
  static int grid_blocks = 0;
  if (!grid_blocks) {
    int dev = 0, cus = 0, per_cu = 0;
    hipGetDevice(&dev);
    hipDeviceGetAttribute(&cus, hipDeviceAttributeMultiprocessorCount, dev);
    hipFuncSetAttribute((const void*)fwd_megakernel, hipFuncAttributeMaxDynamicSharedMemorySize, SMEM_DYN);
    hipOccupancyMaxActiveBlocksPerMultiprocessor(&per_cu, fwd_megakernel, 256, SMEM_DYN);
    if (per_cu > 2) per_cu = 2;
    if (per_cu < 1) per_cu = 1;
    grid_blocks = cus * per_cu;
  }
  if (ws_size < OFF_END) fprintf(stderr, "workspace too small: %zu < %zu\n", ws_size, (size_t)OFF_END);
  Params p{};
  for (int i = 0; i < 32; ++i) p.in[i] = (const float*)d_in[i];
  p.out = (float*)d_out;
  p.ws = (unsigned char*)d_ws;
  hipMemsetAsync(d_ws, 0, 1048576, stream);
  void* args[] = {&p};
  hipError_t e = hipLaunchCooperativeKernel((void*)fwd_megakernel, dim3(grid_blocks), dim3(256), args, SMEM_DYN, stream);
  if (e != hipSuccess) fprintf(stderr, "cooperative launch failed: %s (grid %d)\n", hipGetErrorString(e), grid_blocks);
}
```

Measured before the change: 11.24 ms.

## Pipeline flash attention with direct-to-LDS loads and split scan into halves

The flash attention item now uses global_load_lds with swizzled LDS layouts and a 3-4 stage ring buffer instead of register-staged double buffering. It also folds scale·log2e into the exp2 arguments and hoists the K/V fragment loads ahead of compute. The recurrent scan is split into two halves per head to double the work items, gets a simplified decay formula and a software-pipelined step loop, and runs at raised wave priority. The GEMM MFMA block also gets s_setprio, pack2 uses a native bf16 vector conversion, and ablation/probe hooks are added behind macros. The deeper pipeline costs more LDS, and the rewritten decay formula changes numerics.

```diff
diff --git a/kernel.hip b/kernel.hip
--- a/kernel.hip
+++ b/kernel.hip
@@ -10,6 +10,9 @@
 typedef __attribute__((ext_vector_type(2))) float v2f;
 #define DI __device__ __forceinline__
 
+#ifndef PR_ABL
+#define PR_ABL 0
+#endif
 constexpr int SMEM_BYTES = 73728;
 constexpr int SMEM_DYN = SMEM_BYTES + 64;
 constexpr int DM = 1024, TL = 2304;
@@ -53,7 +56,8 @@
 
 DI u16 f2bf(float f) { uint32_t u = __float_as_uint(f); u += 0x7fffu + ((u >> 16) & 1u); return (u16)(u >> 16); }
 DI float bf2f(u16 h) { return __uint_as_float(((uint32_t)h) << 16); }
-DI uint32_t pack2(float a, float b) { return (uint32_t)f2bf(a) | ((uint32_t)f2bf(b) << 16); }
+typedef __bf16 bf2_t __attribute__((ext_vector_type(2)));
+DI uint32_t pack2(float a, float b) { v2f v = {a, b}; bf2_t r = __builtin_convertvector(v, bf2_t); return __builtin_bit_cast(uint32_t, r); }
 DI float lo2f(uint32_t u) { return __uint_as_float(u << 16); }
 DI float hi2f(uint32_t u) { return __uint_as_float(u & 0xffff0000u); }
 DI float dpp_f(float v, const int ctrl_is_unused) { return v; }
@@ -336,12 +340,14 @@
     for (int mi = 0; mi < MI; ++mi) af[mi] = *(const bf16x8*)(st + aoff + mi * 1024);
 #pragma unroll
     for (int ni = 0; ni < NI; ++ni) bfr[ni] = *(const bf16x8*)(st + boff + ni * 1024);
+    __builtin_amdgcn_s_setprio(1);
 #pragma unroll
     for (int mi = 0; mi < MI; ++mi)
 #pragma unroll
       for (int ni = 0; ni < NI; ++ni)
         acc[mi][ni] = TR ? __builtin_amdgcn_mfma_f32_16x16x32_bf16(bfr[ni], af[mi], acc[mi][ni], 0, 0, 0)
                          : __builtin_amdgcn_mfma_f32_16x16x32_bf16(af[mi], bfr[ni], acc[mi][ni], 0, 0, 0);
+    __builtin_amdgcn_s_setprio(0);
     if (++buf == NS) buf = 0;
   }
   raw_barrier();
@@ -584,14 +590,14 @@
 template <int DQK, int NQ, int MODE>
 __device__ void flash_item(const u16* __restrict__ Qp, int ldq, const u16* __restrict__ Kp, int ldk, const u16* __restrict__ Vtp,
                            int ntiles, u16* __restrict__ Op, int ldo, float scale, bool ropeq, int qtok0,
-                           const float* __restrict__ ropeB, int nat_r, const float* __restrict__ bias_g, u16* sm, const int tid) {
+                           const float* __restrict__ ropeB, int nat_r, const float* __restrict__ bias_g, unsigned char* smem, const int tid, const int abl) {
   constexpr int KS = DQK / 32;
-  constexpr int KROW = DQK + 8;
-  constexpr int KCH = (64 * DQK / 8) / 256;
   constexpr int DCH = DQK / 8;
-  u16* sK = sm;
-  u16* sV = sm + 2 * 64 * KROW;
-  float* sBias = (float*)(sm + 2 * 64 * KROW + 2 * 64 * 72);
+  constexpr int KB_ = 64 * DQK * 2;
+  constexpr int SBF = KB_ + 8192;
+  constexpr int NS = (DQK == 64) ? 4 : 3;
+  constexpr int LK = (64 * DCH) / 256, LPT = LK + 2;
+  float* sBias = (float*)(smem + NS * SBF);
   const int lane = tid & 63, wave = tid >> 6, l15 = lane & 15, quad = lane >> 4;
   const float L2E = 1.4426950408889634f;
   int r0 = 0;
@@ -622,36 +628,40 @@
     }
   }
   auto koff = [&](int t) -> int { return (MODE == 1) ? ((t < 8) ? (256 + (r0 + t) * 64) : ((t - 8) * 64)) : t * 64; };
-  uint4 rk[KCH], rv[2];
-  auto gload = [&](int t) {
+  unsigned char* dstw = smem + (tid & ~63) * 16;
+  auto issue = [&](int t, int buf) {
     const int ko = koff(t);
 #pragma unroll
-    for (int i = 0; i < KCH; ++i) {
-      int id = tid + 256 * i;
-      int row = id / DCH, c = id - row * DCH;
-      rk[i] = *(const uint4*)(Kp + (size_t)(ko + row) * ldk + c * 8);
+    for (int i = 0; i < LK; ++i) {
+      const int L = tid + 256 * i;
+      int row, c;
+      if (DQK == 64) { row = L >> 3; c = (L & 7) ^ (row & 7); }
+      else { row = L / 12; const int pp = L - row * 12; c = (pp & ~3) | ((pp & 3) ^ ((0x1230 >> (((row >> 2) & 3) * 4)) & 3)); }
+      __builtin_amdgcn_global_load_lds((const unsigned*)(Kp + (size_t)(ko + row) * ldk + c * 8), (unsigned*)(dstw + buf * SBF + i * 4096), 16, 0, 0);
     }
 #pragma unroll
     for (int i = 0; i < 2; ++i) {
-      int id = tid + 256 * i;
-      int d = id >> 3, c = id & 7;
-      rv[i] = *(const uint4*)(Vtp + (size_t)d * TL + ko + c * 8);
+      const int L = tid + 256 * i;
+      const int d = L >> 3, c = (L & 7) ^ (d & 7);
+      __builtin_amdgcn_global_load_lds((const unsigned*)(Vtp + (size_t)d * TL + ko + c * 8), (unsigned*)(dstw + buf * SBF + KB_ + i * 4096), 16, 0, 0);
     }
   };
-  auto sstore = [&](int buf) {
-#pragma unroll
-    for (int i = 0; i < KCH; ++i) {
-      int id = tid + 256 * i;
-      int row = id / DCH, c = id - row * DCH;
-      *(uint4*)(sK + buf * 64 * KROW + row * KROW + c * 8) = rk[i];
-    }
-#pragma unroll
-    for (int i = 0; i < 2; ++i) {
-      int id = tid + 256 * i;
-      int d = id >> 3, c = id & 7;
-      *(uint4*)(sV + buf * 64 * 72 + d * 72 + c * 8) = rv[i];
-    }
-  };
+  int koffs[KS];
+#pragma unroll
+  for (int ks = 0; ks < KS; ++ks) {
+    const int c = ks * 4 + quad;
+    if (DQK == 64) koffs[ks] = l15 * 128 + ((c ^ (l15 & 7)) * 16);
+    else koffs[ks] = l15 * 192 + (((c & ~3) | ((c & 3) ^ ((0x1230 >> ((l15 >> 2) * 4)) & 3))) * 16);
+  }
+  int voffs[2][2];
+#pragma unroll
+  for (int kk = 0; kk < 2; ++kk)
+#pragma unroll
+    for (int ab = 0; ab < 2; ++ab) {
+      const int keyb = ((2 * kk + ab) * 16 + quad * 4) * 2;
+      const int c = keyb >> 4;
+      voffs[kk][ab] = l15 * 128 + ((c ^ (l15 & 7)) * 16) + (keyb & 15);
+    }
   f32x4 o[4][NQ];
   float m[NQ], lsum[NQ];
 #pragma unroll
@@ -660,28 +670,54 @@
 #pragma unroll
     for (int dt = 0; dt < 4; ++dt) o[dt][qi] = (f32x4){0.f, 0.f, 0.f, 0.f};
   }
-  gload(0);
-  sstore(0);
-  __syncthreads();
   const int qc = wave * 16 + l15;
   const int st = min(max(qc - 8, 0), 48);
+  GEMM_WAIT_VM(0);
+#pragma unroll
+  for (int s_ = 0; s_ < NS - 1; ++s_)
+    if (s_ < ntiles) issue(s_, s_);
+  int buf = 0;
   for (int t = 0; t < ntiles; ++t) {
-    const int cur = t & 1;
-    if (t + 1 < ntiles) gload(t + 1);
-    const u16* k_s = sK + cur * 64 * KROW;
-    const u16* v_s = sV + cur * 64 * 72;
+    if (!(abl & 4)) {
+      const int rem = ntiles - 1 - t;
+      if (NS == 4) {
+        if (rem >= 2) GEMM_WAIT_VM(8); else if (rem == 1) GEMM_WAIT_VM(4); else GEMM_WAIT_VM(0);
+      } else {
+        if (rem >= 1) GEMM_WAIT_VM(5); else GEMM_WAIT_VM(0);
+      }
+    }
+    if (!(abl & 8)) raw_barrier();
+    if (!(abl & 4) && t + NS - 1 < ntiles) { int nb = buf + NS - 1; if (nb >= NS) nb -= NS; issue(t + NS - 1, nb); }
+    const unsigned char* k_s = smem + buf * SBF;
+    const unsigned char* v_s = k_s + KB_;
     f32x4 s[4][NQ];
-#pragma unroll
-    for (int kt = 0; kt < 4; ++kt) {
-#pragma unroll
-      for (int qi = 0; qi < NQ; ++qi) s[kt][qi] = (f32x4){0.f, 0.f, 0.f, 0.f};
-#pragma unroll
-      for (int ks = 0; ks < KS; ++ks) {
-        bf16x8 kf = *(const bf16x8*)(k_s + (kt * 16 + l15) * KROW + ks * 32 + quad * 8);
-#pragma unroll
-        for (int qi = 0; qi < NQ; ++qi) s[kt][qi] = __builtin_amdgcn_mfma_f32_16x16x32_bf16(kf, qf[qi][ks], s[kt][qi], 0, 0, 0);
-      }
-    }
+    {
+      bf16x8 kf[4][KS];
+#pragma unroll
+      for (int kt = 0; kt < 4; ++kt)
+#pragma unroll
+        for (int ks = 0; ks < KS; ++ks) kf[kt][ks] = *(const bf16x8*)(k_s + kt * 16 * DQK * 2 + koffs[ks]);
+      __builtin_amdgcn_sched_barrier(0);
+#pragma unroll
+      for (int kt = 0; kt < 4; ++kt) {
+#pragma unroll
+        for (int qi = 0; qi < NQ; ++qi) s[kt][qi] = (f32x4){0.f, 0.f, 0.f, 0.f};
+#pragma unroll
+        for (int ks = 0; ks < KS; ++ks)
+#pragma unroll
+          for (int qi = 0; qi < NQ; ++qi) s[kt][qi] = __builtin_amdgcn_mfma_f32_16x16x32_bf16(kf[kt][ks], qf[qi][ks], s[kt][qi], 0, 0, 0);
+      }
+    }
+    uint2 vfa[2][4], vfb[2][4];
+#pragma unroll
+    for (int kk = 0; kk < 2; ++kk)
+#pragma unroll
+      for (int dt = 0; dt < 4; ++dt) {
+        vfa[kk][dt] = *(const uint2*)(v_s + dt * 2048 + voffs[kk][0]);
+        vfb[kk][dt] = *(const uint2*)(v_s + dt * 2048 + voffs[kk][1]);
+      }
+    __builtin_amdgcn_sched_barrier(0);
+    const float c2 = scale * L2E;
     if (MODE == 1 && t < 8) {
       const int drow = r0 + t - nat_r + 7;
 #pragma unroll
@@ -693,34 +729,37 @@
           int bi = drow * 31 + (kc - qc + 15);
           bi = valid ? bi : 0;
           float bv = sBias[bi];
-          s[kt][0][j] = valid ? (s[kt][0][j] * scale + bv) : -INFINITY;
+          s[kt][0][j] = valid ? (s[kt][0][j] * c2 + bv * L2E) : -INFINITY;
         }
-    } else {
-#pragma unroll
-      for (int kt = 0; kt < 4; ++kt)
-#pragma unroll
-        for (int qi = 0; qi < NQ; ++qi)
-#pragma unroll
-          for (int j = 0; j < 4; ++j) s[kt][qi][j] *= scale;
-    }
+    }
+    const bool pre = (MODE == 1 && t < 8);
     bf16x8 pb[NQ][2];
+    if (abl & 1) {
+#pragma unroll
+      for (int qi = 0; qi < NQ; ++qi)
+#pragma unroll
+        for (int kk = 0; kk < 2; ++kk) {
+          uint4 u = make_uint4(pack2(s[2 * kk][qi][0], s[2 * kk][qi][1]), pack2(s[2 * kk][qi][2], s[2 * kk][qi][3]),
+                               pack2(s[2 * kk + 1][qi][0], s[2 * kk + 1][qi][1]), pack2(s[2 * kk + 1][qi][2], s[2 * kk + 1][qi][3]));
+          pb[qi][kk] = __builtin_bit_cast(bf16x8, u);
+        }
+    } else
 #pragma unroll
     for (int qi = 0; qi < NQ; ++qi) {
-      float mx = -INFINITY;
-#pragma unroll
-      for (int kt = 0; kt < 4; ++kt)
-#pragma unroll
-        for (int j = 0; j < 4; ++j) mx = fmaxf(mx, s[kt][qi][j]);
+      float mx = fmaxf(fmaxf(s[0][qi][0], s[0][qi][1]), fmaxf(s[0][qi][2], s[0][qi][3]));
+#pragma unroll
+      for (int kt = 1; kt < 4; ++kt) mx = fmaxf(mx, fmaxf(fmaxf(s[kt][qi][0], s[kt][qi][1]), fmaxf(s[kt][qi][2], s[kt][qi][3])));
       mx = xq_max(mx);
-      const float mnew = fmaxf(m[qi], mx);
-      const float alpha = __builtin_amdgcn_exp2f((m[qi] - mnew) * L2E);
+      const float cc = pre ? 1.f : c2;
+      const float mnew = fmaxf(m[qi], mx * cc);
+      const float alpha = __builtin_amdgcn_exp2f(m[qi] - mnew);
       m[qi] = mnew;
       float ps = 0.f;
 #pragma unroll
       for (int kt = 0; kt < 4; ++kt)
 #pragma unroll
         for (int j = 0; j < 4; ++j) {
-          float pv = __builtin_amdgcn_exp2f((s[kt][qi][j] - mnew) * L2E);
+          float pv = __builtin_amdgcn_exp2f(s[kt][qi][j] * cc - mnew);
           s[kt][qi][j] = pv;
           ps += pv;
         }
@@ -731,29 +770,23 @@
         for (int j = 0; j < 4; ++j) o[dt][qi][j] *= alpha;
 #pragma unroll
       for (int kk = 0; kk < 2; ++kk) {
-        bf16x8 b;
-#pragma unroll
-        for (int j = 0; j < 4; ++j) {
-          b[j] = (short)f2bf(s[2 * kk][qi][j]);
-          b[4 + j] = (short)f2bf(s[2 * kk + 1][qi][j]);
-        }
-        pb[qi][kk] = b;
+        uint4 u = make_uint4(pack2(s[2 * kk][qi][0], s[2 * kk][qi][1]), pack2(s[2 * kk][qi][2], s[2 * kk][qi][3]),
+                             pack2(s[2 * kk + 1][qi][0], s[2 * kk + 1][qi][1]), pack2(s[2 * kk + 1][qi][2], s[2 * kk + 1][qi][3]));
+        pb[qi][kk] = __builtin_bit_cast(bf16x8, u);
       }
     }
 #pragma unroll
     for (int kk = 0; kk < 2; ++kk)
 #pragma unroll
       for (int dt = 0; dt < 4; ++dt) {
-        uint2 va = *(const uint2*)(v_s + (dt * 16 + l15) * 72 + (2 * kk) * 16 + quad * 4);
-        uint2 vb = *(const uint2*)(v_s + (dt * 16 + l15) * 72 + (2 * kk + 1) * 16 + quad * 4);
-        uint4 vv = make_uint4(va.x, va.y, vb.x, vb.y);
+        uint4 vv = make_uint4(vfa[kk][dt].x, vfa[kk][dt].y, vfb[kk][dt].x, vfb[kk][dt].y);
         bf16x8 av = __builtin_bit_cast(bf16x8, vv);
 #pragma unroll
         for (int qi = 0; qi < NQ; ++qi) o[dt][qi] = __builtin_amdgcn_mfma_f32_16x16x32_bf16(av, pb[qi][kk], o[dt][qi], 0, 0, 0);
       }
-    if (t + 1 < ntiles) sstore(cur ^ 1);
-    __syncthreads();
-  }
+    if (++buf == NS) buf = 0;
+  }
+  raw_barrier();
 #pragma unroll
   for (int qi = 0; qi < NQ; ++qi) {
     float l = xq_sum(lsum[qi]);
@@ -766,7 +799,7 @@
   }
 }
 
-__device__ void scan_item(const Params& p, int l, int bl, int h, int dir, unsigned char* smem, const int tid) {
+__device__ void scan_item(const Params& p, int l, int bl, int h, int dir, int half, unsigned char* smem, const int tid, const int abl) {
   float* R = (float*)smem;
   float* V = R + 2048;
   float* KK = V + 2048;
@@ -795,10 +828,10 @@
     waaa[ks] = *(const bf16x8*)(Wl + W_AAA + ((size_t)dir * 512 + h * 64 + nn) * 64 + ks * 32 + quad * 8);
   }
   const int st_t = tid >> 3, part = tid & 7, n0 = part * 8;
-  const int rl = lane >> 2, sl = lane & 3, srow = wave * 16 + rl;
-  v2f S2[8];
-#pragma unroll
-  for (int i = 0; i < 8; ++i) S2[i] = (v2f){0.f, 0.f};
+  const int sl = lane & 7, srow = half * 32 + wave * 8 + (lane >> 3);
+  v2f S2[4];
+#pragma unroll
+  for (int i = 0; i < 4; ++i) S2[i] = (v2f){0.f, 0.f};
   float* MU = (float*)(XA + 32 * 72);
   float* KKC = MU + 320;
   for (int i = tid; i < 384; i += 256) {
@@ -886,7 +919,7 @@
         *(uint4*)(XA + st_t * 72 + n0) = make_uint4(pack2(z[0], z[1]), pack2(z[2], z[3]), pack2(z[4], z[5]), pack2(z[6], z[7]));
 #undef SHIFT8
       }
-      __syncthreads();
+      raw_barrier();
 #pragma unroll
       for (int mt = 0; mt < 2; ++mt) {
         f32x4 aw = (f32x4){0.f, 0.f, 0.f, 0.f}, aa = (f32x4){0.f, 0.f, 0.f, 0.f};
@@ -900,9 +933,7 @@
 #pragma unroll
         for (int j = 0; j < 4; ++j) {
           const int t = mt * 16 + quad * 4 + j;
-          const float u = -(w0 + aw[j]);
-          const float sp = (u > 20.f) ? u : __logf(1.f + __expf(u));
-          const float wv = __expf(-__expf(-sp - 0.5f));
+          const float wv = __expf(-0.6065306597126334f / (1.f + __expf(-(w0 + aw[j]))));
           const float av = 1.f / (1.f + __expf(-(a0 + aa[j])));
           W[t * 64 + nn] = wv;
           T1[t * 64 + nn] = KK[t * 64 + nn] * av;
@@ -913,72 +944,68 @@
         }
       }
       if (cidx + 1 < 72) issue_raw(cidx + 1);
-      __syncthreads();
+      raw_barrier();
       {
-        float4 nkk[4];
-        float nvv;
-        {
-          const int i_ = dir ? 31 : 0;
-#pragma unroll
-          for (int q = 0; q < 4; ++q) nkk[q] = *(const float4*)(KK + i_ * 64 + sl * 16 + q * 4);
-          nvv = V[i_ * 64 + srow];
+        float4 Akk0, Akk1, At0, At1, Ad0, Ad1, Aw0, Aw1, Ar0, Ar1, Bkk0, Bkk1, Bt0, Bt1, Bd0, Bd1, Bw0, Bw1, Br0, Br1;
+        float Av, Bv;
+#define SCAN_LOAD(X, I)                                                  \
+  {                                                                      \
+    const int o_ = (I) * 64 + sl * 8;                                    \
+    X##kk0 = *(const float4*)(KK + o_); X##kk1 = *(const float4*)(KK + o_ + 4); \
+    X##t0 = *(const float4*)(T1 + o_);  X##t1 = *(const float4*)(T1 + o_ + 4);  \
+    X##d0 = *(const float4*)(KD + o_);  X##d1 = *(const float4*)(KD + o_ + 4);  \
+    X##w0 = *(const float4*)(W + o_);   X##w1 = *(const float4*)(W + o_ + 4);   \
+    X##r0 = *(const float4*)(R + o_);   X##r1 = *(const float4*)(R + o_ + 4);   \
+    X##v = V[(I) * 64 + srow];                                           \
+  }
+#define SCAN_EL(C, KDv, T1v, Wv, Rv)                                      \
+  {                                                                      \
+    const v2f kd_ = KDv, t1_ = T1v, w_ = Wv, r_ = Rv;                    \
+    S2[C] = S2[C] * w_ + (vv0 * kd_ + nsa0 * t1_);                       \
+    if ((C) & 1) y1 += S2[C] * r_; else y0 += S2[C] * r_;                \
+  }
+#define SCAN_STEP(X, I)                                                  \
+  {                                                                      \
+    const v2f k0 = (v2f){X##kk0.x, X##kk0.y}, k1 = (v2f){X##kk0.z, X##kk0.w}, k2 = (v2f){X##kk1.x, X##kk1.y}, k3 = (v2f){X##kk1.z, X##kk1.w}; \
+    v2f a0 = S2[0] * k0, a0b = S2[1] * k1;                               \
+    a0 += S2[2] * k2; a0b += S2[3] * k3;                                 \
+    a0 += a0b;                                                           \
+    const float sa0 = row8_sum(a0.x + a0.y);                             \
+    const v2f vv0 = (v2f){X##v, X##v}, nsa0 = (v2f){-sa0, -sa0};         \
+    v2f y0 = (v2f){0.f, 0.f}, y1 = (v2f){0.f, 0.f};                      \
+    SCAN_EL(0, ((v2f){X##d0.x, X##d0.y}), ((v2f){X##t0.x, X##t0.y}), ((v2f){X##w0.x, X##w0.y}), ((v2f){X##r0.x, X##r0.y})) \
+    SCAN_EL(1, ((v2f){X##d0.z, X##d0.w}), ((v2f){X##t0.z, X##t0.w}), ((v2f){X##w0.z, X##w0.w}), ((v2f){X##r0.z, X##r0.w})) \
+    SCAN_EL(2, ((v2f){X##d1.x, X##d1.y}), ((v2f){X##t1.x, X##t1.y}), ((v2f){X##w1.x, X##w1.y}), ((v2f){X##r1.x, X##r1.y})) \
+    SCAN_EL(3, ((v2f){X##d1.z, X##d1.w}), ((v2f){X##t1.z, X##t1.w}), ((v2f){X##w1.z, X##w1.w}), ((v2f){X##r1.z, X##r1.w})) \
+    y0 += y1;                                                            \
+    const float ys0 = row8_sum(y0.x + y0.y);                             \
+    if (sl == 0) Y[(I) * 64 + srow] = ys0;                               \
+  }
+        SCAN_LOAD(A, dir ? 31 : 0);
+        for (int s = 0; s < ((abl & 32) ? 0 : 32); s += 2) {
+          const int i0 = dir ? (31 - s) : s, i1 = dir ? (30 - s) : (s + 1);
+          SCAN_LOAD(B, i1);
+          SCAN_STEP(A, i0);
+          if (s + 2 < 32) { SCAN_LOAD(A, dir ? (29 - s) : (s + 2)); }
+          SCAN_STEP(B, i1);
         }
-        for (int s = 0; s < 32; ++s) {
-          const int i = dir ? (31 - s) : s;
-          float4 t1[4], kd[4], w[4], r[4], kk[4];
-#pragma unroll
-          for (int q = 0; q < 4; ++q) {
-            t1[q] = *(const float4*)(T1 + i * 64 + sl * 16 + q * 4);
-            kd[q] = *(const float4*)(KD + i * 64 + sl * 16 + q * 4);
-            w[q] = *(const float4*)(W + i * 64 + sl * 16 + q * 4);
-            r[q] = *(const float4*)(R + i * 64 + sl * 16 + q * 4);
-            kk[q] = nkk[q];
-          }
-          const float vv = nvv;
-          v2f sa0 = (v2f){0.f, 0.f}, sa1 = (v2f){0.f, 0.f};
-#pragma unroll
-          for (int q = 0; q < 4; ++q) {
-            sa0 += S2[2 * q] * (v2f){kk[q].x, kk[q].y};
-            sa1 += S2[2 * q + 1] * (v2f){kk[q].z, kk[q].w};
-          }
-          if (s + 1 < 32) {
-            const int i_ = dir ? (30 - s) : (s + 1);
-#pragma unroll
-            for (int q = 0; q < 4; ++q) nkk[q] = *(const float4*)(KK + i_ * 64 + sl * 16 + q * 4);
-            nvv = V[i_ * 64 + srow];
-          }
-          sa0 += sa1;
-          const float sa = quad_sum(sa0.x + sa0.y);
-          const v2f vv2 = (v2f){vv, vv}, nsa = (v2f){-sa, -sa};
-          v2f y0 = (v2f){0.f, 0.f}, y1 = (v2f){0.f, 0.f};
-#pragma unroll
-          for (int q = 0; q < 4; ++q) {
-            v2f ta = vv2 * (v2f){kd[q].x, kd[q].y} + nsa * (v2f){t1[q].x, t1[q].y};
-            v2f tb = vv2 * (v2f){kd[q].z, kd[q].w} + nsa * (v2f){t1[q].z, t1[q].w};
-            S2[2 * q] = S2[2 * q] * (v2f){w[q].x, w[q].y} + ta;
-            S2[2 * q + 1] = S2[2 * q + 1] * (v2f){w[q].z, w[q].w} + tb;
-            y0 += S2[2 * q] * (v2f){r[q].x, r[q].y};
-            y1 += S2[2 * q + 1] * (v2f){r[q].z, r[q].w};
-          }
-          y0 += y1;
-          const float y = quad_sum(y0.x + y0.y);
-          if (sl == 0) Y[i * 64 + srow] = y;
-        }
-      }
-      __syncthreads();
+#undef SCAN_LOAD
+#undef SCAN_EL
+#undef SCAN_STEP
+      }
+      raw_barrier();
       {
-        const float* yp = Y + st_t * 64 + n0;
+        const float* yp = Y + st_t * 64 + half * 32 + part * 4;
         const size_t tok = (size_t)(tb + pos0 + st_t);
-        *(uint4*)(Yd + tok * 512 + h * 64 + n0) =
-            make_uint4(pack2(yp[0], yp[1]), pack2(yp[2], yp[3]), pack2(yp[4], yp[5]), pack2(yp[6], yp[7]));
-        if (part == 0) BON[tok * 16 + h * 2 + dir] = BONW[st_t] + BONW[32 + st_t] + BONW[64 + st_t] + BONW[96 + st_t];
+        *(uint2*)(Yd + tok * 512 + h * 64 + half * 32 + part * 4) = make_uint2(pack2(yp[0], yp[1]), pack2(yp[2], yp[3]));
+        if (part == 0 && half == 0) BON[tok * 16 + h * 2 + dir] = BONW[st_t] + BONW[32 + st_t] + BONW[64 + st_t] + BONW[96 + st_t];
       }
     }
   }
   __syncthreads();
 }
 
-__device__ void phase_mixers(const Params& p, int chunk, int l, bool with_ctx, int* counter, unsigned char* smem) {
+__device__ void phase_mixers(const Params& p, int chunk, int l, bool with_ctx, int* counter, unsigned char* smem, u16* dum, int kmask) {
   int& s_item = *(int*)(smem + SMEM_BYTES + 16);
   u16* sm = (u16*)smem;
   u16* P = (u16*)(p.ws + OFF_P);
@@ -989,7 +1016,7 @@
   const u16* VtB = (const u16*)(p.ws + OFF_VTB);
   const u16* VtD = (const u16*)(p.ws + OFF_VTD);
   const float* ropeB = (const float*)(p.ws + OFF_ROPE) + 64 * 16 * 2;
-  const int n_scan = BC * 8 * 2;
+  const int n_scan = BC * 8 * 2 * 2;
   const int n_al = BC * 8 * 16;
   const int n_nat = BC * 8 * 32;
   const int n_cx = BC * 8 * 2;
@@ -1003,8 +1030,11 @@
     __syncthreads();
     if (it >= total) break;
     if (it < n_scan) {
-      int dir = it & 1, h = (it >> 1) & 7, bl = it >> 4;
-      scan_item(p, l, bl, h, dir, smem, otid());
+      if (!(kmask & 1)) continue;
+      int half = it & 1, dir = (it >> 1) & 1, h = (it >> 2) & 7, bl = it >> 5;
+      __builtin_amdgcn_s_setprio(3);
+      scan_item(p, l, bl, h, dir, half, smem, otid(), dum ? PR_ABL : 0);
+      __builtin_amdgcn_s_setprio(0);
       continue;
     }
     it -= n_scan;
@@ -1027,18 +1057,22 @@
       int qt = i2 & 1; h = (i2 >> 1) & 7; bl = i2 >> 4;
       tok0 = (size_t)bl * TL + qt * 128; ntl = 4;
     }
+    {
+      const int cls = (ntl == 36) ? (kind == 0 ? 2 : 4) : (ntl == 12 ? 8 : 16);
+      if (!(kmask & cls)) continue;
+    }
     if (kind == 1) {
       flash_item<96, 2, 0>(QB + tok0 * 768 + h * 96, 768, KB + (size_t)(bl * 8 + h) * TL * 96, 96, VtB + (size_t)(bl * 8 + h) * 64 * TL,
-                           ntl, P + tok0 * NP + O_B + h * 64, NP, scaleB, rq, qtok0, ropeB, 0, nullptr, sm, otid());
+                           ntl, dum ? (dum + tok0 * 1536 + 512 + h * 64) : (P + tok0 * NP + O_B + h * 64), dum ? 1536 : NP, scaleB, rq, qtok0, ropeB, 0, nullptr, smem, otid(), dum ? PR_ABL : 0);
     } else if (kind == 3) {
       u16* q = P + tok0 * NP + PD_Q + h * 64;
-      flash_item<64, 1, 1>(q, NP, P + (size_t)bl * TL * NP + PD_K + h * 64, NP, VtD + (size_t)(bl * 8 + h) * 64 * TL, ntl, q, NP, 0.125f,
-                           false, 0, ropeB, natr, p.in[26] + (size_t)(l * 8 + h) * 15 * 31, sm, otid());
+      flash_item<64, 1, 1>(q, NP, P + (size_t)bl * TL * NP + PD_K + h * 64, NP, VtD + (size_t)(bl * 8 + h) * 64 * TL, ntl, dum ? (dum + tok0 * 1536 + 1024 + h * 64) : q, dum ? 1536 : NP, 0.125f,
+                           false, 0, ropeB, natr, p.in[26] + (size_t)(l * 8 + h) * 15 * 31, smem, otid(), dum ? PR_ABL : 0);
     } else {
       u16* q = P + tok0 * NP + (kind == 0 ? PA_Q : PD_Q) + h * 64;
       const u16* kp = (kind == 0) ? (KA + (size_t)(bl * 2 + (h >> 2)) * TL * 64) : (P + (size_t)bl * TL * NP + PD_K + h * 64);
       const u16* vp = (kind == 0) ? (VtA + (size_t)(bl * 2 + (h >> 2)) * 64 * TL) : (VtD + (size_t)(bl * 8 + h) * 64 * TL);
-      flash_item<64, 2, 0>(q, NP, kp, (kind == 0) ? 64 : NP, vp, ntl, q, NP, 0.125f, false, 0, ropeB, 0, nullptr, sm, otid());
+      flash_item<64, 2, 0>(q, NP, kp, (kind == 0) ? 64 : NP, vp, ntl, dum ? (dum + tok0 * 1536 + (kind == 0 ? 0 : 1024) + h * 64) : q, dum ? 1536 : NP, 0.125f, false, 0, ropeB, 0, nullptr, smem, otid(), dum ? PR_ABL : 0);
     }
   }
 }
@@ -1098,25 +1132,26 @@
   for (int it = blockIdx.x; it < total; it += gridDim.x) {
     if (kind == 0) {
       int dir = it & 1, h = (it >> 1) & 7, bl = it >> 4;
-      scan_item(p, l, bl, h, dir, smem, otid());
+      scan_item(p, l, bl, h, dir, 0, smem, otid(), 0);
+      scan_item(p, l, bl, h, dir, 1, smem, otid(), 0);
     } else if (kind == 1) {
       int qt = it & 15, h = (it >> 4) & 7, bl = it >> 7;
       size_t tok0 = (size_t)bl * TL + 256 + qt * 128;
       flash_item<64, 2, 0>(P + tok0 * NP + PA_Q + h * 64, NP, (const u16*)(p.ws + OFF_KA) + (size_t)(bl * 2 + (h >> 2)) * TL * 64, 64,
                            (const u16*)(p.ws + OFF_VTA) + (size_t)(bl * 2 + (h >> 2)) * 64 * TL, 36, DUM + tok0 * 1024 + h * 64, 1024,
-                           0.125f, false, 0, ropeB, 0, nullptr, sm, otid());
+                           0.125f, false, 0, ropeB, 0, nullptr, smem, otid(), 0);
     } else if (kind == 2) {
       int qt = it & 15, h = (it >> 4) & 7, bl = it >> 7;
       size_t tok0 = (size_t)bl * TL + 256 + qt * 128;
       flash_item<96, 2, 0>((const u16*)(p.ws + OFF_QB) + tok0 * 768 + h * 96, 768, (const u16*)(p.ws + OFF_KB) + (size_t)(bl * 8 + h) * TL * 96,
                            96, (const u16*)(p.ws + OFF_VTB) + (size_t)(bl * 8 + h) * 64 * TL, 36, P + tok0 * NP + O_B + h * 64, NP,
-                           0.10206207261596575f, true, qt * 128, ropeB, 0, nullptr, sm, otid());
+                           0.10206207261596575f, true, qt * 128, ropeB, 0, nullptr, smem, otid(), 0);
     } else {
       int r = it & 31, h = (it >> 5) & 7, bl = it >> 8;
       size_t tok0 = (size_t)bl * TL + 256 + r * 64;
       flash_item<64, 1, 1>(P + tok0 * NP + PD_Q + h * 64, NP, P + (size_t)bl * TL * NP + PD_K + h * 64, NP,
                            (const u16*)(p.ws + OFF_VTD) + (size_t)(bl * 8 + h) * 64 * TL, 12, DUM + tok0 * 1024 + h * 64, 1024, 0.125f,
-                           false, 0, ropeB, r, p.in[26] + (size_t)(l * 8 + h) * 15 * 31, sm, otid());
+                           false, 0, ropeB, r, p.in[26] + (size_t)(l * 8 + h) * 15 * 31, smem, otid(), 0);
     }
   }
 }
@@ -1217,7 +1252,10 @@
         phase_probe(p, l, PR_KIND, smem);
         xcd_barrier(xb);
       }
-      phase_mixers(p, chunk, l, !last, ctr + chunk * 2 + l, smem);
+#ifdef PR_MIX
+      if (chunk == 0) { phase_mixers(p, chunk, l, !last, ctr + 8 + l, smem, (u16*)(p.out + (size_t)BC * 2048 * 1024), PR_MIX); xcd_barrier(xb); }
+#endif
+      phase_mixers(p, chunk, l, !last, ctr + chunk * 2 + l, smem, nullptr, 31);
       xcd_barrier(xb);
       phase_cout(p, l, last);
       xcd_barrier(xb);
```

New measurement: 10.07 ms. 10.4% less time.
